# Optimization experiments

Hardware: AMD Instinct MI355X
Metric: run time of the kernel (lower is better)

## Reference

```python
"""Hybrid decoder residual block (DEPTH layers) with a macaron SwiGLU pair around a gated
parallel token mixer (multi-scale causal pooling || multi-head latent attention) and a
4-head cross-attention into fixed memory tokens.

Per layer l (pre-RMSNorm everywhere):
  h = h + 1/2 * SwiGLU_1(RMSNorm(h))
  u = RMSNorm(h); z = u @ W_in   (one combined projection, columns split into
      [pool channels | MLA q-latent | MLA kv-latent | shared rope key | gate_pool | gate_mla])
  A = multi-scale causal pooling mixer on the pool channels (4 groups, windows 2/4/8/16)
  B = multi-head latent attention (low-rank q/kv, decoupled shared rotary key, QK-norm)
  h = h + (sigmoid(gate_pool) * (A @ W_pa) + sigmoid(gate_mla) * (B @ W_pb)) @ W_out
  h = h + CrossAttn(RMSNorm(h), RMSNorm(mem))  (4 heads, QK-norm)
  h = h + 1/2 * SwiGLU_2(RMSNorm(h))
Inputs: x (BATCH, SEQ, D_MODEL) f32, mem (BATCH, 256, D_MODEL) f32,
        positions (BATCH, SEQ) int32, per-layer weights stacked on a leading DEPTH axis.
Output: (BATCH, SEQ, D_MODEL).
"""
import jax, jax.numpy as jnp
from jax import lax
import numpy as np

D_MODEL = 4096
BATCH = 2
SEQ = 8192
DEPTH = 1

MEM_LEN = 256
D_FF = 11008
POOL_WINDOWS = (2, 4, 8, 16)
N_POOL_GROUPS = len(POOL_WINDOWS)
POOL_GROUP = D_MODEL // 8
POOL_WIDTH = POOL_GROUP * N_POOL_GROUPS
MLA_HEADS = D_MODEL // 256
Q_LORA = D_MODEL // 4
KV_LORA = 512
QK_NOPE = 128
QK_ROPE = 64
V_HEAD = 128
QK_HEAD = QK_NOPE + QK_ROPE
MLA_WIDTH = MLA_HEADS * V_HEAD
X_HEADS = 4
X_HEAD_DIM = 128
X_WIDTH = X_HEADS * X_HEAD_DIM
ROPE_THETA = 10000.0
EPS = 1e-6
Q_BLOCK = 128
IN_SPLITS = (POOL_WIDTH, Q_LORA, KV_LORA, QK_ROPE, D_MODEL, D_MODEL)
IN_WIDTH = sum(IN_SPLITS)


def rmsnorm(x, g):
    xf = x.astype(jnp.float32)
    y = xf * lax.rsqrt(jnp.mean(xf * xf, axis=-1, keepdims=True) + EPS)
    return (y * g.astype(jnp.float32)).astype(x.dtype)


def rope_tables(positions):
    half = QK_ROPE // 2
    inv = 1.0 / (ROPE_THETA ** (jnp.arange(half, dtype=jnp.float32) * (2.0 / QK_ROPE)))
    ang = positions.astype(jnp.float32)[:, :, None] * inv[None, None, :]
    return jnp.cos(ang)[:, :, None, :], jnp.sin(ang)[:, :, None, :]


def apply_rope(x, cos, sin):
    x1, x2 = jnp.split(x.astype(jnp.float32), 2, axis=-1)
    return jnp.concatenate([x1 * cos - x2 * sin, x2 * cos + x1 * sin], axis=-1).astype(x.dtype)


def swiglu(x, w_gu, w_down):
    g, u = jnp.split(x @ w_gu, 2, axis=-1)
    return (jax.nn.silu(g) * u) @ w_down


def causal_multiscale_pool(p, w_pool, pool_scale):
    B, S, _ = p.shape
    t = jnp.arange(S)
    outs = []
    for g, w in zip(jnp.split(p.astype(jnp.float32), N_POOL_GROUPS, axis=-1), POOL_WINDOWS):
        c = jnp.cumsum(g, axis=1)
        c_lag = jnp.pad(c, ((0, 0), (w, 0), (0, 0)))[:, :S]
        cnt = jnp.minimum(t + 1, w).astype(jnp.float32)[None, :, None]
        outs.append((c - c_lag) / cnt - g)
    mixed = jnp.stack(outs, axis=2).astype(p.dtype)
    mixed = jnp.einsum('bsgc,gcd->bsgd', mixed, w_pool)
    return mixed.reshape(B, S, POOL_WIDTH) * pool_scale


def causal_attention(q, k, v):
    B, H, S, Dk = q.shape
    nb = S // Q_BLOCK
    qb = q.reshape(B, H, nb, Q_BLOCK, Dk).transpose(2, 0, 1, 3, 4)
    kpos = jnp.arange(S)
    scale = Dk ** -0.5

    def one_block(args):
        qi, i = args
        s = jnp.einsum('bhqd,bhkd->bhqk', qi, k).astype(jnp.float32) * scale
        qpos = i * Q_BLOCK + jnp.arange(Q_BLOCK)
        s = jnp.where(kpos[None, :] <= qpos[:, None], s, -jnp.inf)
        pr = jax.nn.softmax(s, axis=-1).astype(v.dtype)
        return jnp.einsum('bhqk,bhkd->bhqd', pr, v)

    out = lax.map(one_block, (qb, jnp.arange(nb)))
    return out.transpose(1, 2, 0, 3, 4).reshape(B, H, S, v.shape[-1])


def setup_inputs(seed: int = 0) -> dict:
    key = jax.random.key(seed)
    ks = iter(jax.random.split(key, 40))

    def w(shape, fan_in):
        return jax.random.normal(next(ks), shape, jnp.float32) * (fan_in ** -0.5)

    def gain(n):
        return 1.0 + 0.02 * jax.random.normal(next(ks), (DEPTH, n), jnp.float32)

    L = DEPTH
    x = jax.random.normal(next(ks), (BATCH, SEQ, D_MODEL), jnp.float32)
    mem = jax.random.normal(next(ks), (BATCH, MEM_LEN, D_MODEL), jnp.float32)
    offset = jax.random.randint(next(ks), (BATCH, 1), 0, 1024, dtype=jnp.int32)
    positions = offset + jnp.arange(SEQ, dtype=jnp.int32)[None, :]
    return {
        "x": x, "mem": mem, "positions": positions,
        "ffn1_norm": gain(D_MODEL),
        "ffn1_w_gu": w((L, D_MODEL, 2 * D_FF), D_MODEL),
        "ffn1_w_down": w((L, D_FF, D_MODEL), D_FF),
        "mix_norm": gain(D_MODEL),
        "w_in": w((L, D_MODEL, IN_WIDTH), D_MODEL),
        "w_pool": w((L, N_POOL_GROUPS, POOL_GROUP, POOL_GROUP), POOL_GROUP),
        "pool_scale": gain(POOL_WIDTH),
        "q_latent_norm": gain(Q_LORA),
        "kv_latent_norm": gain(KV_LORA),
        "w_uq": w((L, Q_LORA, MLA_HEADS * QK_HEAD), Q_LORA),
        "w_ukv": w((L, KV_LORA, MLA_HEADS * (QK_NOPE + V_HEAD)), KV_LORA),
        "q_nope_norm": gain(QK_NOPE),
        "k_nope_norm": gain(QK_NOPE),
        "q_rope_norm": gain(QK_ROPE),
        "k_rope_norm": gain(QK_ROPE),
        "w_branch_pool": w((L, POOL_WIDTH, D_MODEL), POOL_WIDTH),
        "w_branch_mla": w((L, MLA_WIDTH, D_MODEL), MLA_WIDTH),
        "w_out": w((L, D_MODEL, D_MODEL), D_MODEL),
        "x_norm": gain(D_MODEL),
        "mem_norm": gain(D_MODEL),
        "w_xq": w((L, D_MODEL, X_WIDTH), D_MODEL),
        "w_xkv": w((L, D_MODEL, 2 * X_WIDTH), D_MODEL),
        "xq_norm": gain(X_HEAD_DIM),
        "xk_norm": gain(X_HEAD_DIM),
        "w_xo": w((L, X_WIDTH, D_MODEL), X_WIDTH),
        "ffn2_norm": gain(D_MODEL),
        "ffn2_w_gu": w((L, D_MODEL, 2 * D_FF), D_MODEL),
        "ffn2_w_down": w((L, D_FF, D_MODEL), D_FF),
    }


def reference(x, mem, positions, ffn1_norm, ffn1_w_gu, ffn1_w_down, mix_norm, w_in, w_pool,
              pool_scale, q_latent_norm, kv_latent_norm, w_uq, w_ukv, q_nope_norm, k_nope_norm,
              q_rope_norm, k_rope_norm, w_branch_pool, w_branch_mla, w_out, x_norm, mem_norm,
              w_xq, w_xkv, xq_norm, xk_norm, w_xo, ffn2_norm, ffn2_w_gu, ffn2_w_down):
    B, S, _ = x.shape
    M = mem.shape[1]
    cos, sin = rope_tables(positions)
    split_idx = [int(v) for v in np.cumsum(IN_SPLITS)[:-1]]
    h = x
    for l in range(DEPTH):
        h = h + 0.5 * swiglu(rmsnorm(h, ffn1_norm[l]), ffn1_w_gu[l], ffn1_w_down[l])

        u = rmsnorm(h, mix_norm[l])
        z_pool, z_q, z_kv, z_kr, g_pool, g_mla = jnp.split(u @ w_in[l], split_idx, axis=-1)

        a_out = causal_multiscale_pool(z_pool, w_pool[l], pool_scale[l])

        c_q = rmsnorm(z_q, q_latent_norm[l])
        q = (c_q @ w_uq[l]).reshape(B, S, MLA_HEADS, QK_HEAD)
        q_nope = rmsnorm(q[..., :QK_NOPE], q_nope_norm[l])
        q_rope = apply_rope(rmsnorm(q[..., QK_NOPE:], q_rope_norm[l]), cos, sin)
        c_kv = rmsnorm(z_kv, kv_latent_norm[l])
        kv = (c_kv @ w_ukv[l]).reshape(B, S, MLA_HEADS, QK_NOPE + V_HEAD)
        k_nope = rmsnorm(kv[..., :QK_NOPE], k_nope_norm[l])
        v = kv[..., QK_NOPE:]
        k_rope = apply_rope(rmsnorm(z_kr, k_rope_norm[l])[:, :, None, :], cos, sin)
        q_full = jnp.concatenate([q_nope, q_rope], axis=-1)
        k_full = jnp.concatenate([k_nope, jnp.broadcast_to(k_rope, (B, S, MLA_HEADS, QK_ROPE))], axis=-1)
        attn = causal_attention(q_full.transpose(0, 2, 1, 3), k_full.transpose(0, 2, 1, 3),
                                v.transpose(0, 2, 1, 3))
        b_out = attn.transpose(0, 2, 1, 3).reshape(B, S, MLA_WIDTH)

        merged = (jax.nn.sigmoid(g_pool) * (a_out @ w_branch_pool[l])
                  + jax.nn.sigmoid(g_mla) * (b_out @ w_branch_mla[l]))
        h = h + merged @ w_out[l]

        uq = rmsnorm(h, x_norm[l])
        mn = rmsnorm(mem, mem_norm[l])
        xq = rmsnorm((uq @ w_xq[l]).reshape(B, S, X_HEADS, X_HEAD_DIM), xq_norm[l])
        xk, xv = jnp.split(mn @ w_xkv[l], 2, axis=-1)
        xk = rmsnorm(xk.reshape(B, M, X_HEADS, X_HEAD_DIM), xk_norm[l])
        xv = xv.reshape(B, M, X_HEADS, X_HEAD_DIM)
        s = jnp.einsum('bshd,bmhd->bhsm', xq, xk).astype(jnp.float32) * (X_HEAD_DIM ** -0.5)
        pr = jax.nn.softmax(s, axis=-1).astype(xv.dtype)
        xo = jnp.einsum('bhsm,bmhd->bshd', pr, xv).reshape(B, S, X_WIDTH)
        h = h + xo @ w_xo[l]

        h = h + 0.5 * swiglu(rmsnorm(h, ffn2_norm[l]), ffn2_w_gu[l], ffn2_w_down[l])
    return h
```

## Files before the change

### kernel.hip

```cpp
#include <hip/hip_runtime.h>
#include <cstdio>
#include <cstdint>

#ifndef MK_ONE_LAUNCH
#define MK_ONE_LAUNCH 1
#endif

#define LAS __attribute__((address_space(3)))
#define GAS __attribute__((address_space(1)))
typedef unsigned short bf16_t;
typedef short bf16x8 __attribute__((ext_vector_type(8)));
typedef short s16x4 __attribute__((ext_vector_type(4)));
typedef float f32x2 __attribute__((ext_vector_type(2)));
typedef float f32x4 __attribute__((ext_vector_type(4)));
typedef float f32x16 __attribute__((ext_vector_type(16)));
typedef unsigned u32x2 __attribute__((ext_vector_type(2)));
typedef unsigned u32x4 __attribute__((ext_vector_type(4)));

constexpr int D = 4096, SEQ = 8192, M = 16384, MMEM = 512, FF = 11008;
constexpr int ZW = 12032;
constexpr int Z_ZP = 0, Z_ZQ = 2048, Z_ZKV = 3072, Z_GP = 3584, Z_GM = 7680, Z_KR = 11776;
constexpr int NH = 16, QW = 3072, KVW = 4096, AW = 2048;
constexpr float EPS = 1e-6f;
constexpr float LOG2E = 1.4426950408889634f;
constexpr float QSCALE = 0.07216878364870323f * LOG2E;
constexpr float XSCALE = 0.08838834764831845f * LOG2E;

constexpr size_t MiB = 1u << 20;
constexpr size_t WS_CTL = 0, CTL_ZERO_BYTES = 1 * MiB;
constexpr size_t WS_WGU = 1 * MiB, WS_WDN = 173 * MiB, WS_WIN = 259 * MiB, WS_WPOOL = 353 * MiB, WS_WUQ = 355 * MiB, WS_WUKV = 361 * MiB,
                 WS_WBP = 365 * MiB, WS_WBM = 381 * MiB, WS_WOUT = 397 * MiB, WS_WXQ = 429 * MiB, WS_WXKV = 433 * MiB, WS_WXO = 441 * MiB;
constexpr size_t WS_XN = 445 * MiB, WS_MN = 573 * MiB, WS_XKV = 577 * MiB, WS_XKB = 579 * MiB, WS_XVB = 579 * MiB + 512 * 1024;
constexpr size_t WS_R = 580 * MiB;
constexpr size_t WS_HID = WS_R, WS_Z = WS_R, WS_CQ = WS_R + 376 * MiB, WS_CKV = WS_R + 408 * MiB, WS_KR = WS_R + 424 * MiB, WS_PM = WS_R + 426 * MiB,
                 WS_Q = WS_R + 490 * MiB, WS_KV = WS_R + 586 * MiB, WS_AO = WS_R + 714 * MiB, WS_BO = WS_R + 778 * MiB, WS_END = WS_R + 842 * MiB;
constexpr size_t WS_XQP = WS_R, WS_XO = WS_R + 64 * MiB;
constexpr int CW_BAR = 4096;

constexpr int RING_BYTES = 131072, LDSCTL_OFF = RING_BYTES, MISC_OFF = LDSCTL_OFF + 320, LDS_BYTES = 147456;

__device__ __forceinline__ unsigned cvt_pk_bf16(float lo, float hi) { unsigned r; asm volatile("v_cvt_pk_bf16_f32 %0, %1, %2" : "=v"(r) : "v"(lo), "v"(hi)); return r; }
__device__ __forceinline__ float bf_lo(unsigned u) { return __builtin_bit_cast(float, u << 16); }
__device__ __forceinline__ float bf_hi(unsigned u) { return __builtin_bit_cast(float, u & 0xffff0000u); }
__device__ __forceinline__ float sigmoidf_(float x) { return __builtin_amdgcn_rcpf(1.0f + __builtin_amdgcn_exp2f(-x * LOG2E)); }

namespace pg8 {
constexpr int BM = 256, BK = 64, HALF = 128, HTB = HALF * BK * 2, STAGE_BYTES = 8 * HTB, NXCD = 8, WGM = 8;
__host__ __device__ __forceinline__ int lds_byte(int r, int c) { const int st = (r >> 4) * 2 + (c >> 5), rr = r & 15, cc = c & 31, ob = rr * 64 + cc * 2; return st * 1024 + (ob ^ (((ob >> 9) & 1) << 5)); }
__host__ __device__ __forceinline__ void stage_rc(int b, int& R, int& C) { const int st = b / 1024, sb = b % 1024, swz = sb ^ (((sb >> 9) & 1) << 5); R = (st >> 1) * 16 + swz / 64; C = (st & 1) * 32 + (swz % 64) / 2; }
__host__ __device__ __forceinline__ int perm32(int rho) { const int n = rho >> 4, i = rho & 15; return 8 * (i >> 2) + 4 * n + (i & 3); }

struct Unit { int pm, pn; };
struct Gemm { const bf16_t* A; const bf16_t* Bt; int lda, ldb, K; int ashift, astride, bmask, bstride; };
__device__ __forceinline__ Gemm mk_gemm(const bf16_t* A, const bf16_t* Bt, int lda, int ldb, int K) { Gemm g; g.A = A; g.Bt = Bt; g.lda = lda; g.ldb = ldb; g.K = K; g.ashift = 30; g.astride = 0; g.bmask = 0x7fffffff; g.bstride = 0; return g; }

struct StaticOrder {
    int nM, nN, nwg, G, c;
    __host__ __device__ void init(int nM_, int nN_, int G_, int c_) { nM = nM_; nN = nN_; nwg = nM * nN; G = G_; c = c_; }
    __host__ __device__ bool next(int i, Unit& u) const {
        const long L = (long)i * G + c; if (L >= nwg) return false;
        int wgid = (int)L; { const int q = nwg / NXCD, r = nwg % NXCD, xcd = wgid % NXCD, off = wgid / NXCD; wgid = (xcd < r ? xcd * (q + 1) : r * (q + 1) + (xcd - r) * q) + off; }
        const int nig = WGM * nN, gid = wgid / nig, fm = gid * WGM, gsz = (nM - fm) < WGM ? (nM - fm) : WGM;
        u.pm = fm + ((wgid % nig) % gsz); u.pn = (wgid % nig) / gsz; return true;
    }
};

struct EpiSwiGLU {
    static constexpr bool PERM = true;
    bf16_t* H; int ldh;
    __device__ __forceinline__ void operator()(const f32x4 (&acc)[2][2][4][2], const Unit& u, int wr, int wc, int fr, int fq) const {
        const int row0 = u.pm * BM + wr * 64 + fr, col0 = u.pn * HALF + wc * 32 + 8 * fq;
#pragma unroll
        for (int ai = 0; ai < 2; ++ai)
#pragma unroll
            for (int m = 0; m < 4; ++m) {
                float h[8];
#pragma unroll
                for (int n = 0; n < 2; ++n)
#pragma unroll
                    for (int e = 0; e < 4; ++e) { const float g = acc[ai][0][m][n][e], up = acc[ai][1][m][n][e]; h[n * 4 + e] = g * sigmoidf_(g) * up; }
                u32x4 w; w.x = cvt_pk_bf16(h[0], h[1]); w.y = cvt_pk_bf16(h[2], h[3]); w.z = cvt_pk_bf16(h[4], h[5]); w.w = cvt_pk_bf16(h[6], h[7]);
                *(u32x4*)(H + (size_t)(row0 + ai * HALF + m * 16) * ldh + col0) = w; }
    }
};
struct EpiResF32 {
    static constexpr bool PERM = false;
    const float* base; float* out; int ldc; float alpha;
    __device__ __forceinline__ void operator()(const f32x4 (&acc)[2][2][4][2], const Unit& u, int wr, int wc, int fr, int fq) const {
        const int row0 = u.pm * BM + wr * 64 + fr, col0 = u.pn * BM + wc * 32 + 4 * fq;
#pragma unroll
        for (int ai = 0; ai < 2; ++ai)
#pragma unroll
            for (int m = 0; m < 4; ++m) { const size_t off = (size_t)(row0 + ai * HALF + m * 16) * ldc + col0;
#pragma unroll
                for (int bj = 0; bj < 2; ++bj)
#pragma unroll
                    for (int n = 0; n < 2; ++n) { const f32x4 b = *(const f32x4*)(base + off + bj * HALF + n * 16); *(f32x4*)(out + off + bj * HALF + n * 16) = b + acc[ai][bj][m][n] * alpha; } }
    }
};
struct EpiBf16S {
    static constexpr bool PERM = true;
    bf16_t* O; int ldc; const float* colscale;
    __device__ __forceinline__ void operator()(const f32x4 (&acc)[2][2][4][2], const Unit& u, int wr, int wc, int fr, int fq) const {
        const int row0 = u.pm * BM + wr * 64 + fr, col0 = u.pn * BM + wc * 32 + 8 * fq;
        f32x4 sv[2][2];
#pragma unroll
        for (int bj = 0; bj < 2; ++bj)
#pragma unroll
            for (int n = 0; n < 2; ++n) sv[bj][n] = colscale ? *(const f32x4*)(colscale + col0 + bj * HALF + 4 * n) : (f32x4){1.f, 1.f, 1.f, 1.f};
#pragma unroll
        for (int ai = 0; ai < 2; ++ai)
#pragma unroll
            for (int m = 0; m < 4; ++m) { bf16_t* rowp = O + (size_t)(row0 + ai * HALF + m * 16) * ldc + col0;
#pragma unroll
                for (int bj = 0; bj < 2; ++bj) { const f32x4 v0 = acc[ai][bj][m][0] * sv[bj][0], v1 = acc[ai][bj][m][1] * sv[bj][1];
                    u32x4 w; w.x = cvt_pk_bf16(v0[0], v0[1]); w.y = cvt_pk_bf16(v0[2], v0[3]); w.z = cvt_pk_bf16(v1[0], v1[1]); w.w = cvt_pk_bf16(v1[2], v1[3]);
                    *(u32x4*)(rowp + bj * HALF) = w; } }
    }
};
template <bool ADD> struct EpiMerge {
    static constexpr bool PERM = true;
    bf16_t* O; int ldc; const bf16_t* gate; int ldg;
    __device__ __forceinline__ void operator()(const f32x4 (&acc)[2][2][4][2], const Unit& u, int wr, int wc, int fr, int fq) const {
        const int row0 = u.pm * BM + wr * 64 + fr, col0 = u.pn * BM + wc * 32 + 8 * fq;
#pragma unroll
        for (int ai = 0; ai < 2; ++ai)
#pragma unroll
            for (int m = 0; m < 4; ++m) { const size_t r = (size_t)(row0 + ai * HALF + m * 16);
#pragma unroll
                for (int bj = 0; bj < 2; ++bj) {
                    const u32x4 gv = *(const u32x4*)(gate + r * ldg + col0 + bj * HALF);
                    u32x4 ov = (u32x4){0u, 0u, 0u, 0u}; if (ADD) ov = *(const u32x4*)(O + r * ldc + col0 + bj * HALF);
                    const f32x4 a0 = acc[ai][bj][m][0], a1 = acc[ai][bj][m][1];
                    float v[8];
                    v[0] = sigmoidf_(bf_lo(gv.x)) * a0[0]; v[1] = sigmoidf_(bf_hi(gv.x)) * a0[1]; v[2] = sigmoidf_(bf_lo(gv.y)) * a0[2]; v[3] = sigmoidf_(bf_hi(gv.y)) * a0[3];
                    v[4] = sigmoidf_(bf_lo(gv.z)) * a1[0]; v[5] = sigmoidf_(bf_hi(gv.z)) * a1[1]; v[6] = sigmoidf_(bf_lo(gv.w)) * a1[2]; v[7] = sigmoidf_(bf_hi(gv.w)) * a1[3];
                    if (ADD) { v[0] += bf_lo(ov.x); v[1] += bf_hi(ov.x); v[2] += bf_lo(ov.y); v[3] += bf_hi(ov.y); v[4] += bf_lo(ov.z); v[5] += bf_hi(ov.z); v[6] += bf_lo(ov.w); v[7] += bf_hi(ov.w); }
                    u32x4 w; w.x = cvt_pk_bf16(v[0], v[1]); w.y = cvt_pk_bf16(v[2], v[3]); w.z = cvt_pk_bf16(v[4], v[5]); w.w = cvt_pk_bf16(v[6], v[7]);
                    *(u32x4*)(O + r * ldc + col0 + bj * HALF) = w; } }
    }
};
struct EpiF32Split {
    static constexpr bool PERM = false;
    float* O; int ldc; int tmask, tshift; size_t sstride;
    __device__ __forceinline__ void operator()(const f32x4 (&acc)[2][2][4][2], const Unit& u, int wr, int wc, int fr, int fq) const {
        float* base = O + (size_t)(u.pn >> tshift) * sstride;
        const int row0 = u.pm * BM + wr * 64 + fr, col0 = (u.pn & tmask) * BM + wc * 32 + 4 * fq;
#pragma unroll
        for (int ai = 0; ai < 2; ++ai)
#pragma unroll
            for (int m = 0; m < 4; ++m) { float* rowp = base + (size_t)(row0 + ai * HALF + m * 16) * ldc + col0;
#pragma unroll
                for (int bj = 0; bj < 2; ++bj)
#pragma unroll
                    for (int n = 0; n < 2; ++n) *(f32x4*)(rowp + bj * HALF + n * 16) = acc[ai][bj][m][n]; }
    }
};

template <class Epi, class Sched, bool ALIGN_EPI = true>
__device__ __forceinline__ void gemm_phase(LAS unsigned char* lds, const Gemm g, const Sched& S, const Epi& E) {
    int tid = threadIdx.x; asm volatile("" : "+v"(tid));
    const int wid = __builtin_amdgcn_readfirstlane(tid >> 6), lane = tid & 63, wr = wid >> 2, wc = wid & 3, fr = lane & 15, fq = lane >> 4;
    const int K = g.K, nt = K / BK;
    unsigned voffA[2], voffB[2];
#pragma unroll
    for (int i = 0; i < 2; ++i) { int R, C; stage_rc(tid * 16 + i * 8192, R, C); const int Rb = Epi::PERM ? ((R & ~31) + perm32(R & 31)) : R;
        voffA[i] = (unsigned)(R * g.lda + C) * 2u; voffB[i] = (unsigned)(Rb * g.ldb + C) * 2u; }
    const size_t kstep = (size_t)(BK * 2);
    const size_t hstepA = (size_t)HALF * g.lda * 2, hstepB = (size_t)HALF * g.ldb * 2;
    const unsigned ldsw = (unsigned)wid * 1024u;
    const int aoff = lds_byte(wr * 64 + fr, fq * 8), boff = lds_byte(wc * 32 + fr, fq * 8);
#define PG8_SA(b, h) (((b) * 2 + (h)) * HTB)
#define PG8_SB(b, h) ((4 + (b) * 2 + (h)) * HTB)
#define PG8_STAGE(bufoff, gbase, voff) do { _Pragma("unroll") for (int _i = 0; _i < 2; ++_i) \
        __builtin_amdgcn_global_load_lds((const unsigned*)((const char*)(gbase) + (voff)[_i]), (LAS unsigned*)(lds + (bufoff) + ldsw + _i * 8192), 16, 0, 0); } while (0)
#define PG8_LDA(dst, b, h) do { _Pragma("unroll") for (int m = 0; m < 4; ++m) _Pragma("unroll") for (int k = 0; k < 2; ++k) dst[m][k] = *(const LAS bf16x8*)(lds + PG8_SA(b, h) + aoff + m * 2048 + k * 1024); } while (0)
#define PG8_LDB(dst, b, h) do { _Pragma("unroll") for (int n = 0; n < 2; ++n) _Pragma("unroll") for (int k = 0; k < 2; ++k) dst[n][k] = *(const LAS bf16x8*)(lds + PG8_SB(b, h) + boff + n * 2048 + k * 1024); } while (0)
#define PG8_MMA(ai, bj, At, Bt) do { __builtin_amdgcn_s_setprio(1); _Pragma("unroll") for (int m = 0; m < 4; ++m) _Pragma("unroll") for (int n = 0; n < 2; ++n) _Pragma("unroll") for (int k = 0; k < 2; ++k) \
        acc[ai][bj][m][n] = __builtin_amdgcn_mfma_f32_16x16x32_bf16(Bt[n][k], At[m][k], acc[ai][bj][m][n], 0, 0, 0); __builtin_amdgcn_s_setprio(0); } while (0)
#define PG8_WAIT_V(n) asm volatile("s_waitcnt vmcnt(" #n ")" ::: "memory")
#define PG8_WAIT_L(n) asm volatile("s_waitcnt lgkmcnt(" #n ")" ::: "memory")
#define PG8_BAR __builtin_amdgcn_s_barrier()
#define PG8_SCHED __builtin_amdgcn_sched_barrier(0)
#define PG8_APTR(u) ((const char*)g.A + ((size_t)(u).pm * BM * g.lda + (size_t)((u).pn >> g.ashift) * g.astride) * 2)
#define PG8_BPTR(u) ((const char*)g.Bt + ((size_t)((u).pn & g.bmask) * BM * g.ldb + (size_t)((u).pn >> g.ashift) * g.bstride) * 2)
    Unit cur, nxt; int ui = 0;
    if (!S.next(0, cur)) return;
    f32x4 acc[2][2][4][2];
#pragma unroll
    for (int a = 0; a < 2; ++a)
#pragma unroll
        for (int b = 0; b < 2; ++b)
#pragma unroll
            for (int m = 0; m < 4; ++m)
#pragma unroll
                for (int n = 0; n < 2; ++n) acc[a][b][m][n] = (f32x4){0.f, 0.f, 0.f, 0.f};
    bf16x8 At[4][2], B0[2][2], B1[2][2];
    const char* cA = PG8_APTR(cur); const char* cB = PG8_BPTR(cur);
    PG8_STAGE(PG8_SB(0, 0), cB, voffB); PG8_STAGE(PG8_SB(0, 1), cB + hstepB, voffB); PG8_STAGE(PG8_SA(0, 0), cA, voffA); PG8_STAGE(PG8_SA(0, 1), cA + hstepA, voffA);
    if (wr == 1) PG8_BAR;
    PG8_WAIT_V(2); PG8_BAR;
    PG8_STAGE(PG8_SB(1, 0), cB + kstep, voffB); PG8_STAGE(PG8_SA(1, 0), cA + kstep, voffA); PG8_STAGE(PG8_SB(1, 1), cB + hstepB + kstep, voffB);
    PG8_WAIT_V(6); PG8_BAR;
    for (;;) {
        const bool has_next = S.next(ui + 1, nxt);
        const char* nA = has_next ? PG8_APTR(nxt) : cA; const char* nB = has_next ? PG8_BPTR(nxt) : cB;
        for (int t = 0; t < nt; t += 2) {
            const bool last = (t == nt - 2);
            const char* a1 = cA + (size_t)(t + 1) * kstep;
            const char* a2 = last ? nA : cA + (size_t)(t + 2) * kstep; const char* b2 = last ? nB : cB + (size_t)(t + 2) * kstep;
            const char* a3 = a2 + kstep; const char* b3 = b2 + kstep;
            PG8_LDB(B0, 0, 0); PG8_LDB(B1, 0, 1); PG8_SCHED; PG8_LDA(At, 0, 0); PG8_STAGE(PG8_SA(1, 1), a1 + hstepA, voffA);
            PG8_WAIT_V(8); PG8_WAIT_L(0); PG8_BAR; PG8_MMA(0, 0, At, B0); PG8_MMA(0, 1, At, B1); PG8_BAR; PG8_SCHED;
            PG8_LDA(At, 0, 1); PG8_STAGE(PG8_SB(0, 0), b2, voffB); PG8_STAGE(PG8_SB(0, 1), b2 + hstepB, voffB); PG8_STAGE(PG8_SA(0, 0), a2, voffA);
            PG8_WAIT_V(8); PG8_WAIT_L(0); PG8_BAR; PG8_MMA(1, 0, At, B0); PG8_MMA(1, 1, At, B1); PG8_BAR; PG8_SCHED;
            PG8_LDB(B0, 1, 0); PG8_LDB(B1, 1, 1); PG8_SCHED; PG8_LDA(At, 1, 0); PG8_STAGE(PG8_SA(0, 1), a2 + hstepA, voffA);
            PG8_WAIT_V(8); PG8_WAIT_L(0); PG8_BAR; PG8_MMA(0, 0, At, B0); PG8_MMA(0, 1, At, B1); PG8_BAR; PG8_SCHED;
            PG8_LDA(At, 1, 1); PG8_STAGE(PG8_SB(1, 0), b3, voffB); PG8_STAGE(PG8_SB(1, 1), b3 + hstepB, voffB); PG8_STAGE(PG8_SA(1, 0), a3, voffA);
            PG8_WAIT_V(8); PG8_WAIT_L(0); PG8_BAR; PG8_MMA(1, 0, At, B0); PG8_MMA(1, 1, At, B1); PG8_BAR; PG8_SCHED;
        }
        if constexpr (ALIGN_EPI) { if (wr == 0) PG8_BAR; }
        E(acc, cur, wr, wc, fr, fq);
        if (!has_next) break;
#pragma unroll
        for (int a = 0; a < 2; ++a)
#pragma unroll
            for (int b = 0; b < 2; ++b)
#pragma unroll
                for (int m = 0; m < 4; ++m)
#pragma unroll
                    for (int n = 0; n < 2; ++n) acc[a][b][m][n] = (f32x4){0.f, 0.f, 0.f, 0.f};
        cur = nxt; cA = nA; cB = nB; ++ui;
        if constexpr (ALIGN_EPI) { if (wr == 1) PG8_BAR; }
    }
    PG8_WAIT_V(0);
    if constexpr (!ALIGN_EPI) { if (wr == 0) PG8_BAR; }
    PG8_BAR;
#undef PG8_SA
#undef PG8_SB
#undef PG8_STAGE
#undef PG8_LDA
#undef PG8_LDB
#undef PG8_MMA
#undef PG8_WAIT_V
#undef PG8_WAIT_L
#undef PG8_BAR
#undef PG8_SCHED
#undef PG8_APTR
#undef PG8_BPTR
}
}

namespace att {
constexpr int KVBLK = 64, QBLK = 32, NW = 8;
constexpr int SHM_V = KVBLK * 128 * 2;
constexpr float THR2 = 11.5f;
#define ATT_KSWZ(row, colB, KROW) ((row) * (KROW) + (colB))
#define ATT_SBAR() __builtin_amdgcn_sched_barrier(0)
__device__ __forceinline__ int crow(int r, int hi) { return (r & 3) + 8 * (r >> 2) + 4 * hi; }

__device__ __forceinline__ void partialSM(f32x16& p0, f32x16& p1, float& m_reg, float& mn, float& alpha) {
    float pmax = p0[0];
#pragma unroll
    for (int r = 1; r < 16; ++r) pmax = fmaxf(pmax, p0[r]);
#pragma unroll
    for (int r = 0; r < 16; ++r) pmax = fmaxf(pmax, p1[r]);
    { auto rr = __builtin_amdgcn_permlane32_swap(__float_as_uint(pmax), __float_as_uint(pmax), false, false);
      pmax = fmaxf(__uint_as_float(rr[0]), __uint_as_float(rr[1])); }
    if (__builtin_expect(__all(pmax - m_reg <= THR2), 1)) { mn = m_reg; alpha = 1.f; }
    else { mn = fmaxf(m_reg, pmax); alpha = __builtin_amdgcn_exp2f(m_reg - mn); m_reg = mn; }
#pragma unroll
    for (int r = 0; r < 16; ++r) p0[r] = p0[r] - mn;
#pragma unroll
    for (int r = 0; r < 16; ++r) p1[r] = p1[r] - mn;
#pragma unroll
    for (int r = 0; r < 16; ++r) p0[r] = __builtin_amdgcn_exp2f(p0[r]);
}
__device__ __forceinline__ void finishSM(f32x16& p0, f32x16& p1, float alpha, float& l_reg, bf16x8& pa0, bf16x8& pa1, bf16x8& pa2, bf16x8& pa3) {
#pragma unroll
    for (int r = 0; r < 16; ++r) p1[r] = __builtin_amdgcn_exp2f(p1[r]);
    float ps = 0;
#pragma unroll
    for (int r = 0; r < 16; ++r) ps += p0[r];
#pragma unroll
    for (int r = 0; r < 16; ++r) ps += p1[r];
    { auto rr = __builtin_amdgcn_permlane32_swap(__float_as_uint(ps), __float_as_uint(ps), false, false);
      ps = __uint_as_float(rr[0]) + __uint_as_float(rr[1]); }
    l_reg = l_reg * alpha + ps;
#define ATT_PK4(P, BASE, OUT) do { unsigned a0 = cvt_pk_bf16(P[BASE + 0], P[BASE + 1]), a1 = cvt_pk_bf16(P[BASE + 2], P[BASE + 3]);   \
    unsigned b0 = cvt_pk_bf16(P[BASE + 4], P[BASE + 5]), b1 = cvt_pk_bf16(P[BASE + 6], P[BASE + 7]);                              \
    auto r0 = __builtin_amdgcn_permlane32_swap(a0, b0, false, false); auto r1 = __builtin_amdgcn_permlane32_swap(a1, b1, false, false); \
    u32x4 w = {r0[0], r1[0], r0[1], r1[1]}; OUT = __builtin_bit_cast(bf16x8, w); } while (0)
    ATT_PK4(p0, 0, pa0); ATT_PK4(p0, 8, pa1); ATT_PK4(p1, 0, pa2); ATT_PK4(p1, 8, pa3);
#undef ATT_PK4
}
template <int DK> __device__ __forceinline__ void qkt(f32x16& p0, f32x16& p1, const char* Ks, const bf16x8* qr, int r32, int hi) {
    p0 = f32x16{}; p1 = f32x16{};
#pragma unroll
    for (int d0 = 0; d0 < DK / 16; ++d0) { const int cb = (d0 * 16 + hi * 8) * 2;
        const bf16x8 b0 = *reinterpret_cast<const bf16x8*>(Ks + ATT_KSWZ(r32, cb, DK * 2 + 16));
        const bf16x8 b1 = *reinterpret_cast<const bf16x8*>(Ks + ATT_KSWZ(32 + r32, cb, DK * 2 + 16));
        p0 = __builtin_amdgcn_mfma_f32_32x32x16_bf16(b0, qr[d0], p0, 0, 0, 0);
        p1 = __builtin_amdgcn_mfma_f32_32x32x16_bf16(b1, qr[d0], p1, 0, 0, 0); }
}
__device__ __forceinline__ void cmask(f32x16& p0, f32x16& p1, int t, int qrel, int hi) {
    const float ninf = -__builtin_inff();
#pragma unroll
    for (int r = 0; r < 16; ++r) { const int k0 = 64 * t + crow(r, hi); if (k0 > qrel) p0[r] = ninf; if (k0 + 32 > qrel) p1[r] = ninf; }
}
__device__ __forceinline__ int v_st(int k, int c) { const int kk = (k & ~0xC) | ((k & 4) << 1) | ((k & 8) >> 1); return ((kk >> 3) * 4 + (c >> 5)) * 512 + ((kk & 7) * 32 + (c & 31)) * 2; }
__device__ __forceinline__ int v_rd_base(int lane) { return ((lane & 3) << 3) | (((lane >> 2) & 3) << 6) | (((lane >> 4) & 1) << 5) | (((lane >> 5) & 1) << 8); }
constexpr int v_rd_off(int d0, int ks, int half) { return d0 * 512 + ks * 4096 + half * 2048; }
template <int OFF> __device__ __forceinline__ s16x4 tr_read(int vb) {
    s16x4 r; asm volatile("ds_read_b64_tr_b16 %0, %1 offset:%2" : "=&v"(r) : "v"(vb), "i"(OFF) : "memory"); return r;
}
template <int D0> __device__ __forceinline__ void pv_one(f32x16& od, int vb, bf16x8 pa0, bf16x8 pa1, bf16x8 pa2, bf16x8 pa3) {
    const s16x4 l0 = tr_read<v_rd_off(D0, 0, 0)>(vb), h0 = tr_read<v_rd_off(D0, 0, 1)>(vb), l1 = tr_read<v_rd_off(D0, 1, 0)>(vb), h1 = tr_read<v_rd_off(D0, 1, 1)>(vb);
    const s16x4 l2 = tr_read<v_rd_off(D0, 2, 0)>(vb), h2 = tr_read<v_rd_off(D0, 2, 1)>(vb), l3 = tr_read<v_rd_off(D0, 3, 0)>(vb), h3 = tr_read<v_rd_off(D0, 3, 1)>(vb);
    asm volatile("s_waitcnt lgkmcnt(0)" ::: "memory"); ATT_SBAR();
#define ATT_PK(L, H) (bf16x8){L[0], L[1], L[2], L[3], H[0], H[1], H[2], H[3]}
    od = __builtin_amdgcn_mfma_f32_32x32x16_bf16(pa0, ATT_PK(l0, h0), od, 0, 0, 0);
    od = __builtin_amdgcn_mfma_f32_32x32x16_bf16(pa1, ATT_PK(l1, h1), od, 0, 0, 0);
    od = __builtin_amdgcn_mfma_f32_32x32x16_bf16(pa2, ATT_PK(l2, h2), od, 0, 0, 0);
    od = __builtin_amdgcn_mfma_f32_32x32x16_bf16(pa3, ATT_PK(l3, h3), od, 0, 0, 0);
#undef ATT_PK
}
__device__ __forceinline__ void pv_d0(f32x16* o, int vb, bf16x8 pa0, bf16x8 pa1, bf16x8 pa2, bf16x8 pa3) {
    pv_one<0>(o[0], vb, pa0, pa1, pa2, pa3); pv_one<1>(o[1], vb, pa0, pa1, pa2, pa3); pv_one<2>(o[2], vb, pa0, pa1, pa2, pa3); pv_one<3>(o[3], vb, pa0, pa1, pa2, pa3);
}

template <int DK, bool CAUSAL>
__device__ __forceinline__ void attn_unit(const bf16x8 (&qr)[DK / 16], const bf16_t* __restrict__ Kn, int ldk, const bf16_t* __restrict__ Kr, int ldkr,
                                          const bf16_t* __restrict__ V, int ldv, bf16_t* __restrict__ O, int ldo, int NT, char* lds) {
    constexpr int KROW = DK * 2 + 16, SHM_K = KVBLK * KROW;
    int tid = threadIdx.x; asm volatile("" : "+v"(tid));
    const int wid = tid >> 6, lane = tid & 63, r32 = lane & 31, hi = lane >> 5;
    char* V_lds = lds; char* K_lds = lds + 2 * SHM_V;
    float* wsf = (float*)(lds + 2 * SHM_V + 2 * SHM_K) + wid * 64; float* li_l = wsf; float* al_l = wsf + 32;
    float m_reg = -1e30f, l_reg = 0; f32x16 o[4] = {};
    const int sr = tid >> 4, sc = (tid & 15) * 8, vst0 = v_st(sr, sc), vst1 = v_st(32 + sr, sc);
    const int rr = tid >> 3, rc = (tid & 7) * 8;
    const int vb0 = (int)(uintptr_t)V_lds + v_rd_base(lane);
    bf16x8 vs0, vs1, ks0, ks1, kr0;
#define SLOAD(k0) do { vs0 = *(const bf16x8*)(V + (size_t)((k0) + sr) * ldv + sc); vs1 = *(const bf16x8*)(V + (size_t)((k0) + 32 + sr) * ldv + sc); \
    ks0 = *(const bf16x8*)(Kn + (size_t)((k0) + sr) * ldk + sc); ks1 = *(const bf16x8*)(Kn + (size_t)((k0) + 32 + sr) * ldk + sc); \
    if constexpr (DK == 192) kr0 = *(const bf16x8*)(Kr + (size_t)((k0) + rr) * ldkr + rc); } while (0)
#define SWRITE(b) do { *(bf16x8*)(V_lds + (b) * SHM_V + vst0) = vs0; *(bf16x8*)(V_lds + (b) * SHM_V + vst1) = vs1; const int kc = sc * 2; \
    *(bf16x8*)(K_lds + (b) * SHM_K + ATT_KSWZ(sr, kc, KROW)) = ks0; *(bf16x8*)(K_lds + (b) * SHM_K + ATT_KSWZ(32 + sr, kc, KROW)) = ks1; \
    if constexpr (DK == 192) *(bf16x8*)(K_lds + (b) * SHM_K + ATT_KSWZ(rr, 256 + rc * 2, KROW)) = kr0; } while (0)
#define SWAIT() asm volatile("s_waitcnt vmcnt(0)" ::: "memory")
#define RESC(a) do { if (__any((a) < 1.f)) { if (hi == 0) al_l[r32] = (a); asm volatile("s_waitcnt lgkmcnt(0)" ::: "memory"); \
    _Pragma("unroll") for (int d = 0; d < 4; ++d) _Pragma("unroll") for (int r = 0; r < 16; ++r) o[d][r] *= al_l[crow(r, hi)]; } } while (0)
#define MASK(P0, P1, j) do { if (CAUSAL) { const int t_ = (j) - (NT - 4); if (t_ >= 0 && 64 * t_ + 63 > 32 * wid) cmask(P0, P1, t_, 32 * wid + r32, hi); } } while (0)
    f32x16 p0, p1; float mn, al; bf16x8 pa0, pa1, pa2, pa3;
    SLOAD(0); SWAIT(); SWRITE(0); __syncthreads();
#define ATT_STEP(j, b) do { \
        if ((j) + 1 < NT) SLOAD(((j) + 1) * KVBLK); ATT_SBAR(); \
        qkt<DK>(p0, p1, K_lds + (b) * SHM_K, qr, r32, hi); MASK(p0, p1, (j)); partialSM(p0, p1, m_reg, mn, al); RESC(al); \
        finishSM(p0, p1, al, l_reg, pa0, pa1, pa2, pa3); ATT_SBAR(); \
        pv_d0(o, vb0 + (b) * SHM_V, pa0, pa1, pa2, pa3); \
        if ((j) + 1 < NT) { SWAIT(); SWRITE((b) ^ 1); } \
        __syncthreads(); } while (0)
    for (int j = 0; j < NT; j += 2) { ATT_STEP(j, 0); ATT_STEP(j + 1, 1); }
#undef ATT_STEP
    if (hi == 0) li_l[r32] = l_reg; asm volatile("s_waitcnt lgkmcnt(0)" ::: "memory");
    float rli[16];
#pragma unroll
    for (int r = 0; r < 16; ++r) rli[r] = __builtin_amdgcn_rcpf(li_l[crow(r, hi)]);
    bf16_t* Ow = O + (size_t)(wid * QBLK) * ldo;
#pragma unroll
    for (int r = 0; r < 16; ++r) { const int orow = crow(r, hi);
#pragma unroll
        for (int d0 = 0; d0 < 4; ++d0) { const unsigned w = cvt_pk_bf16(o[d0][r] * rli[r], 0.f); Ow[(size_t)orow * ldo + d0 * 32 + r32] = (bf16_t)(w & 0xffffu); } }
    __syncthreads();
#undef SLOAD
#undef SWRITE
#undef SWAIT
#undef RESC
#undef MASK
}
}

#define XB_TMO      128
#define XB_XCNT(j)  (256  + 64 * (j))
#define XB_XSUB(j)  (1280 + 64 * (j))
#define XB_XGEN(j)  (2304 + 64 * (j))
#define XB_TOP      3328
#define XB_TOPGEN   3392
#define XCD_BAR_WORDS 3456
#define XB_SPIN_CAP (1u << 18)
__device__ __forceinline__ unsigned xb_ld(unsigned* p)              { return __hip_atomic_load(p, __ATOMIC_RELAXED, __HIP_MEMORY_SCOPE_AGENT); }
__device__ __forceinline__ unsigned xb_add(unsigned* p, unsigned v) { return __hip_atomic_fetch_add(p, v, __ATOMIC_RELAXED, __HIP_MEMORY_SCOPE_AGENT); }
__device__ __forceinline__ unsigned xb_xcc_id() { return (unsigned)__builtin_amdgcn_s_getreg((3 << 11) | 20) & 0xFu; }
#define XB_SPIN(cond, bar) do { unsigned _sp = 0; while (cond) { __builtin_amdgcn_s_sleep(1); \
    if ((++_sp & 255u) == 0u) { if (xb_ld(&(bar)[XB_TMO])) break; if (_sp > XB_SPIN_CAP) { atomicAdd(&(bar)[XB_TMO], 1u); break; } } } } while (0)
struct XcdBarrier { unsigned* bar; unsigned x; volatile LAS unsigned* st; };
__device__ __forceinline__ XcdBarrier xcd_barrier_post(unsigned* bar, volatile LAS unsigned* st) {
    XcdBarrier b; b.bar = bar; b.x = xb_xcc_id(); b.st = st;
    if (threadIdx.x == 0) (void)xb_add(&bar[XB_XCNT(b.x)], 1u);
    return b;
}
__device__ __forceinline__ void xcd_barrier_complete(unsigned* bar, unsigned x, unsigned& nloc, unsigned& nx) {
    const unsigned G = gridDim.x * gridDim.y * gridDim.z;
    unsigned sum, cnt, mine, sp = 0u;
    for (;;) {
        sum = 0u; cnt = 0u; mine = 0u;
#pragma unroll
        for (unsigned j = 0; j < 16; ++j) { const unsigned c = xb_ld(&bar[XB_XCNT(j)]); sum += c; cnt += (c > 0u) ? 1u : 0u; mine = (j == x) ? c : mine; }
        if (sum == G) break;
        __builtin_amdgcn_s_sleep(1);
        if ((++sp & 255u) == 0u) { if (xb_ld(&bar[XB_TMO])) break; if (sp > XB_SPIN_CAP) { atomicAdd(&bar[XB_TMO], 1u); break; } }
    }
    nloc = mine > 0u ? mine : 1u; nx = cnt > 0u ? cnt : 1u;
}
__device__ __forceinline__ void xcd_barrier(const XcdBarrier& b) {
    asm volatile("s_waitcnt vmcnt(0)" ::: "memory");
    __syncthreads();
    if (threadIdx.x == 0) {
        unsigned* bar = b.bar;
        __builtin_amdgcn_s_waitcnt(0);
        unsigned nloc = b.st[0], nx = b.st[1];
        if (nloc == 0u) { xcd_barrier_complete(bar, b.x, nloc, nx); b.st[0] = nloc; b.st[1] = nx; }
        const unsigned old = xb_add(&bar[XB_XSUB(b.x)], 1u);
        const unsigned gen = old / nloc;
        if (old + 1u == (gen + 1u) * nloc) {
            __builtin_amdgcn_fence(__ATOMIC_RELEASE, "agent");
            asm volatile("s_waitcnt vmcnt(0)" ::: "memory");
            const unsigned og = xb_add(&bar[XB_TOP], 1u);
            const unsigned tg = og / nx;
            if (og + 1u == (tg + 1u) * nx) xb_add(&bar[XB_TOPGEN], 1u);
            else XB_SPIN(xb_ld(&bar[XB_TOPGEN]) == tg, bar);
            __builtin_amdgcn_fence(__ATOMIC_ACQUIRE, "agent");
            xb_add(&bar[XB_XGEN(b.x)], 1u);
            asm volatile("s_waitcnt vmcnt(0)" ::: "memory");
        } else {
            XB_SPIN(xb_ld(&bar[XB_XGEN(b.x)]) == gen, bar);
            __builtin_amdgcn_fence(__ATOMIC_ACQUIRE, "agent");
            asm volatile("s_waitcnt vmcnt(0)" ::: "memory");
        }
    }
    __syncthreads();
}

constexpr int NWAVES = 8;
enum { I_X = 0, I_MEM, I_POS, I_F1N, I_F1GU, I_F1DN, I_MIXN, I_WIN, I_WPOOL, I_PSCALE, I_QLN, I_KVLN, I_WUQ, I_WUKV, I_QNN, I_KNN, I_QRN, I_KRN,
       I_WBP, I_WBM, I_WOUT, I_XNORM, I_MEMN, I_WXQ, I_WXKV, I_XQN, I_XKN, I_WXO, I_F2N, I_F2GU, I_F2DN, N_IN };
struct Params { const float* in[N_IN]; float* out; unsigned char* ws; int ph_lo, ph_hi; };
static_assert(sizeof(Params) == (N_IN + 2) * 8 + 8, "Params has no padding");


__constant__ float c_inv_freq[32] = {
    1.000000000e+00f, 7.498942018e-01f, 5.623413324e-01f, 4.216965139e-01f, 3.162277639e-01f, 2.371373922e-01f, 1.778279394e-01f, 1.333521456e-01f,
    1.000000015e-01f, 7.498941571e-02f, 5.623412877e-02f, 4.216964915e-02f, 3.162277862e-02f, 2.371373586e-02f, 1.778279431e-02f, 1.333521493e-02f,
    9.999999776e-03f, 7.498942316e-03f, 5.623413250e-03f, 4.216964822e-03f, 3.162277862e-03f, 2.371373819e-03f, 1.778279431e-03f, 1.333521446e-03f,
    1.000000047e-03f, 7.498941850e-04f, 5.623413017e-04f, 4.216965463e-04f, 3.162277862e-04f, 2.371373848e-04f, 1.778279402e-04f, 1.333521504e-04f};

#define LDS_WAIT() asm volatile("s_waitcnt lgkmcnt(0)" ::: "memory")
__device__ __forceinline__ float wave_sum(float v) {
#pragma unroll
    for (int o = 1; o < 64; o <<= 1) v += __shfl_xor(v, o);
    return v;
}
__device__ __forceinline__ unsigned f2bf(float f) { unsigned u = __builtin_bit_cast(unsigned, f); return (u + 0x7fffu + ((u >> 16) & 1u)) >> 16; }
__device__ __forceinline__ unsigned pk2(float lo, float hi) { return f2bf(lo) | (f2bf(hi) << 16); }

template <int MAP> __device__ __forceinline__ int dst_row_of(int n0) {
    if (MAP == 1) { const int isu = n0 >= FF, j = isu ? n0 - FF : n0; return (j >> 7) * 256 + isu * 128 + (j & 127); }
    if (MAP == 2) { if (n0 < 3584) return n0; if (n0 < 3648) return Z_KR + (n0 - 3584); if (n0 < 7744) return Z_GP + (n0 - 3648); return Z_GM + (n0 - 7744); }
    return n0;
}
template <int MAP> __device__ __forceinline__ void transpose_item(const float* W, int K, int N, bf16_t* WT, LAS float* scr, int item, int lane) {
    const int nblk = N / 32, kb = item / nblk, nb = item % nblk, k0 = 64 * kb, n0 = 32 * nb, d0 = dst_row_of<MAP>(n0);
#pragma unroll 8
    for (int i = 0; i < 32; ++i) { const int kk = 2 * i + (lane >> 5); scr[kk * 33 + (lane & 31)] = W[(size_t)(k0 + kk) * N + n0 + (lane & 31)]; }
    LDS_WAIT(); asm volatile("" ::: "memory");
    const int c = lane & 7;
#pragma unroll
    for (int j = 0; j < 4; ++j) { const int n = (lane >> 3) + 8 * j; const LAS float* s = scr + (8 * c) * 33 + n;
        u32x4 o; o.x = pk2(s[0 * 33], s[1 * 33]); o.y = pk2(s[2 * 33], s[3 * 33]); o.z = pk2(s[4 * 33], s[5 * 33]); o.w = pk2(s[6 * 33], s[7 * 33]);
        *(GAS u32x4*)(WT + (size_t)(d0 + n) * K + k0 + 8 * c) = o; }
    LDS_WAIT(); asm volatile("" ::: "memory");
}
__device__ __forceinline__ void rms_row_4096(const float* xrow, const float* gain, bf16_t* orow, int lane) {
    const f32x4* xr = (const f32x4*)xrow + lane * 2; const f32x4* gr = (const f32x4*)gain + lane * 2;
    f32x4 v[16]; float s = 0.f;
#pragma unroll
    for (int j = 0; j < 8; ++j) { v[2 * j] = xr[128 * j]; v[2 * j + 1] = xr[128 * j + 1];
        s += (v[2 * j].x * v[2 * j].x + v[2 * j].y * v[2 * j].y) + (v[2 * j].z * v[2 * j].z + v[2 * j].w * v[2 * j].w);
        s += (v[2 * j + 1].x * v[2 * j + 1].x + v[2 * j + 1].y * v[2 * j + 1].y) + (v[2 * j + 1].z * v[2 * j + 1].z + v[2 * j + 1].w * v[2 * j + 1].w); }
    const float rstd = rsqrtf(wave_sum(s) * (1.f / 4096.f) + EPS);
    u32x4* o16 = (u32x4*)orow + lane;
#pragma unroll
    for (int j = 0; j < 8; ++j) { const f32x4 g0 = gr[128 * j], g1 = gr[128 * j + 1]; const f32x4 a = v[2 * j] * rstd * g0, b = v[2 * j + 1] * rstd * g1;
        u32x4 w; w.x = cvt_pk_bf16(a.x, a.y); w.y = cvt_pk_bf16(a.z, a.w); w.z = cvt_pk_bf16(b.x, b.y); w.w = cvt_pk_bf16(b.z, b.w); o16[64 * j] = w; }
}
__device__ __forceinline__ void unpack8(const u32x4 v, float (&f)[8]) { f[0] = bf_lo(v.x); f[1] = bf_hi(v.x); f[2] = bf_lo(v.y); f[3] = bf_hi(v.y); f[4] = bf_lo(v.z); f[5] = bf_hi(v.z); f[6] = bf_lo(v.w); f[7] = bf_hi(v.w); }
__device__ __forceinline__ u32x4 pack8(const float (&f)[8]) { u32x4 w; w.x = cvt_pk_bf16(f[0], f[1]); w.y = cvt_pk_bf16(f[2], f[3]); w.z = cvt_pk_bf16(f[4], f[5]); w.w = cvt_pk_bf16(f[6], f[7]); return w; }

constexpr int N_PHASES = 19;

__global__ void __launch_bounds__(NWAVES * 64, 2) mk_fwd(Params P) {
    extern __shared__ __attribute__((aligned(16))) unsigned char lds_raw[];
#define LDSP ((LAS unsigned char*)lds_raw)
#define WSB (P.ws)
    unsigned* ctl = (unsigned*)(WSB + WS_CTL);
    for (int u = threadIdx.x; u < (LDS_BYTES - LDSCTL_OFF) / 4; u += NWAVES * 64) ((LAS unsigned*)(LDSP + LDSCTL_OFF))[u] = 0u;
    __syncthreads();
#if MK_ONE_LAUNCH
    (void)xcd_barrier_post(ctl + CW_BAR, (volatile LAS unsigned*)(LDSP + MISC_OFF) + 8);
#define GRID_BAR() do { XcdBarrier b_; b_.bar = (unsigned*)(WSB + WS_CTL) + CW_BAR; b_.x = xb_xcc_id(); b_.st = (volatile LAS unsigned*)((LAS unsigned char*)lds_raw + MISC_OFF) + 8; xcd_barrier(b_); } while (0)
    constexpr int lo = 0, hi = N_PHASES;
#else
#define GRID_BAR() do { } while (0)
    const int lo = P.ph_lo, hi = P.ph_hi;
#endif
#ifndef MK_PHASES
#define MK_PHASES 0x7ffff
#endif
#define IN(k) ((((MK_PHASES) >> (k)) & 1) && lo <= (k) && (k) < hi)
#define SEAM(k) do { if (IN(k) && IN((k) + 1)) GRID_BAR(); } while (0)
#define PHASE_IDS() int tid_ = threadIdx.x; asm volatile("" : "+v"(tid_)); const int lane = tid_ & 63, wave_ = __builtin_amdgcn_readfirstlane(tid_ >> 6); \
    const int G_ = gridDim.x, vcu_ = (G_ % 8 == 0) ? ((int)blockIdx.x % 8) * (G_ / 8) + (int)blockIdx.x / 8 : (int)blockIdx.x, gw = vcu_ * NWAVES + wave_, NGW = G_ * NWAVES; (void)gw; (void)NGW; (void)lane; (void)vcu_; (void)wave_

#define WGU ((bf16_t*)(WSB + WS_WGU))
#define WDN ((bf16_t*)(WSB + WS_WDN))
#define WIN ((bf16_t*)(WSB + WS_WIN))
#define WPOOL ((bf16_t*)(WSB + WS_WPOOL))
#define WUQ ((bf16_t*)(WSB + WS_WUQ))
#define WUKV ((bf16_t*)(WSB + WS_WUKV))
#define WBP ((bf16_t*)(WSB + WS_WBP))
#define WBM ((bf16_t*)(WSB + WS_WBM))
#define WOUT ((bf16_t*)(WSB + WS_WOUT))
#define WXQ ((bf16_t*)(WSB + WS_WXQ))
#define WXKV ((bf16_t*)(WSB + WS_WXKV))
#define WXO ((bf16_t*)(WSB + WS_WXO))
#define XN ((bf16_t*)(WSB + WS_XN))
#define MN ((bf16_t*)(WSB + WS_MN))
#define XKV ((float*)(WSB + WS_XKV))
#define XKB ((bf16_t*)(WSB + WS_XKB))
#define XVB ((bf16_t*)(WSB + WS_XVB))
#define HID ((bf16_t*)(WSB + WS_HID))
#define Z ((bf16_t*)(WSB + WS_Z))
#define CQ ((bf16_t*)(WSB + WS_CQ))
#define CKV ((bf16_t*)(WSB + WS_CKV))
#define KR ((bf16_t*)(WSB + WS_KR))
#define PM ((bf16_t*)(WSB + WS_PM))
#define QB ((bf16_t*)(WSB + WS_Q))
#define KVB ((bf16_t*)(WSB + WS_KV))
#define AO ((bf16_t*)(WSB + WS_AO))
#define BO ((bf16_t*)(WSB + WS_BO))
#define MG XN
#define XQP ((float*)(WSB + WS_XQP))
#define XO ((bf16_t*)(WSB + WS_XO))
#define OUT (P.out)

#define TRANSPOSE_JOB(MAP, SRC, KK, NN, DST) { const int nit = ((KK) / 64) * ((NN) / 32); if (r < nit) { transpose_item<MAP>((SRC), (KK), (NN), (DST), scr, r, lane); continue; } r -= nit; }

    if (IN(0)) {
        PHASE_IDS();
        LAS float* scr = (LAS float*)(LDSP + wave_ * 16384);
        constexpr int TOT = (D / 64) * (2 * FF / 32) + (FF / 64) * (D / 32) + (D / 64) * (11840 / 32) + (2048 / 64) * (512 / 32) + (1024 / 64) * (3072 / 32) + (512 / 64) * (4096 / 32)
                          + 2 * (2048 / 64) * (4096 / 32) + (4096 / 64) * (4096 / 32) + (4096 / 64) * (512 / 32) + (4096 / 64) * (1024 / 32) + (512 / 64) * (4096 / 32);
        for (int it = gw; it < TOT; it += NGW) {
            int r = it;
            TRANSPOSE_JOB(1, P.in[I_F1GU], D, 2 * FF, WGU)
            TRANSPOSE_JOB(0, P.in[I_F1DN], FF, D, WDN)
            TRANSPOSE_JOB(2, P.in[I_WIN], D, 11840, WIN)
            TRANSPOSE_JOB(0, P.in[I_WPOOL], 2048, 512, WPOOL)
            TRANSPOSE_JOB(0, P.in[I_WUQ], 1024, 3072, WUQ)
            TRANSPOSE_JOB(0, P.in[I_WUKV], 512, 4096, WUKV)
            TRANSPOSE_JOB(0, P.in[I_WBP], 2048, 4096, WBP)
            TRANSPOSE_JOB(0, P.in[I_WBM], 2048, 4096, WBM)
            TRANSPOSE_JOB(0, P.in[I_WOUT], 4096, 4096, WOUT)
            TRANSPOSE_JOB(0, P.in[I_WXQ], 4096, 512, WXQ)
            TRANSPOSE_JOB(0, P.in[I_WXKV], 4096, 1024, WXKV)
            TRANSPOSE_JOB(0, P.in[I_WXO], 512, 4096, WXO)
        }
        { u32x4* zp = (u32x4*)(WIN + (size_t)11840 * D); const int n16 = 192 * D * 2 / 16; for (int i = gw * 64 + lane; i < n16; i += NGW * 64) zp[i] = (u32x4){0u, 0u, 0u, 0u}; }
        for (int m = gw; m < M; m += NGW) rms_row_4096(P.in[I_X] + (size_t)m * D, P.in[I_F1N], XN + (size_t)m * D, lane);
        for (int m = gw; m < MMEM; m += NGW) rms_row_4096(P.in[I_MEM] + (size_t)m * D, P.in[I_MEMN], MN + (size_t)m * D, lane);
    }
    SEAM(0);
    if (IN(1)) {
        pg8::Gemm g = pg8::mk_gemm(XN, WGU, D, D, D); pg8::StaticOrder S; S.init(M / 256, FF / 128, (int)gridDim.x, (int)blockIdx.x);
        pg8::EpiSwiGLU E{HID, FF};
        pg8::gemm_phase(LDSP, g, S, E);
    }
    SEAM(1);
    if (IN(2)) {
        pg8::Gemm g = pg8::mk_gemm(HID, WDN, FF, FF, FF); pg8::StaticOrder S; S.init(M / 256, D / 256, (int)gridDim.x, (int)blockIdx.x);
        pg8::EpiResF32 E{P.in[I_X], OUT, D, 0.5f};
        pg8::gemm_phase(LDSP, g, S, E);
    }
    SEAM(2);
    if (IN(3)) {
        PHASE_IDS();
        for (int m = gw; m < M; m += NGW) rms_row_4096(OUT + (size_t)m * D, P.in[I_MIXN], XN + (size_t)m * D, lane);
        LAS float* scr = (LAS float*)(LDSP + wave_ * 16384);
        constexpr int TOT = (D / 64) * (2 * FF / 32) + (FF / 64) * (D / 32);
        for (int it = gw; it < TOT; it += NGW) {
            int r = it;
            TRANSPOSE_JOB(1, P.in[I_F2GU], D, 2 * FF, WGU)
            TRANSPOSE_JOB(0, P.in[I_F2DN], FF, D, WDN)
        }
    }
    SEAM(3);
    if (IN(4)) {
        { pg8::Gemm g = pg8::mk_gemm(XN, WIN, D, D, D); pg8::StaticOrder S; S.init(M / 256, ZW / 256, (int)gridDim.x, (int)blockIdx.x);
          pg8::EpiBf16S E{Z, ZW, nullptr};
          pg8::gemm_phase(LDSP, g, S, E); }
        { pg8::Gemm g = pg8::mk_gemm(MN, WXKV, D, D, D); pg8::StaticOrder S; S.init(MMEM / 256, 1024 / 256, (int)gridDim.x, (int)((blockIdx.x + 64u) % (unsigned)(int)gridDim.x));
          pg8::EpiF32Split E{XKV, 1024, 0x7fffffff, 30, 0};
          pg8::gemm_phase(LDSP, g, S, E); }
    }
    SEAM(4);
    if (IN(5)) {
        PHASE_IDS();
        const float* gq = P.in[I_QLN]; const float* gkv = P.in[I_KVLN]; const float* gkr = P.in[I_KRN]; const int* pos = (const int*)P.in[I_POS];
        for (int m = gw; m < M; m += NGW) {
            const bf16_t* zr = Z + (size_t)m * ZW;
            {
                float a[8], b[8]; unpack8(*(const u32x4*)(zr + Z_ZQ + lane * 8), a); unpack8(*(const u32x4*)(zr + Z_ZQ + 512 + lane * 8), b);
                float s = 0.f;
#pragma unroll
                for (int e = 0; e < 8; ++e) s += a[e] * a[e] + b[e] * b[e];
                const float rstd = rsqrtf(wave_sum(s) * (1.f / 1024.f) + EPS);
#pragma unroll
                for (int e = 0; e < 8; ++e) { a[e] *= rstd * gq[lane * 8 + e]; b[e] *= rstd * gq[512 + lane * 8 + e]; }
                *(u32x4*)(CQ + (size_t)m * 1024 + lane * 8) = pack8(a); *(u32x4*)(CQ + (size_t)m * 1024 + 512 + lane * 8) = pack8(b); }
            {
                float a[8]; unpack8(*(const u32x4*)(zr + Z_ZKV + lane * 8), a);
                float s = 0.f;
#pragma unroll
                for (int e = 0; e < 8; ++e) s += a[e] * a[e];
                const float rstd = rsqrtf(wave_sum(s) * (1.f / 512.f) + EPS);
#pragma unroll
                for (int e = 0; e < 8; ++e) a[e] *= rstd * gkv[lane * 8 + e];
                *(u32x4*)(CKV + (size_t)m * 512 + lane * 8) = pack8(a); }
            {
                const float x = bf_lo((unsigned)zr[Z_KR + lane]);
                const float rstd = rsqrtf(wave_sum(x * x) * (1.f / 64.f) + EPS);
                const float y = x * rstd * gkr[lane], yp = __shfl_xor(y, 32);
                const float ang = (float)pos[m] * c_inv_freq[lane & 31], cs = cosf(ang), sn = sinf(ang);
                const float o = (lane < 32) ? (y * cs - yp * sn) : (y * cs + yp * sn);
                KR[(size_t)m * 64 + lane] = (bf16_t)f2bf(o); }
            {
                const int t = m & (SEQ - 1);
#pragma unroll
                for (int g = 0; g < 4; ++g) { const int w = 2 << g; float acc[8], own[8];
                    unpack8(*(const u32x4*)(zr + Z_ZP + g * 512 + lane * 8), own);
#pragma unroll
                    for (int e = 0; e < 8; ++e) acc[e] = own[e];
                    const int nb = t < (w - 1) ? t : (w - 1);
                    for (int j = 1; j <= nb; ++j) { float v[8]; unpack8(*(const u32x4*)(zr - (size_t)j * ZW + Z_ZP + g * 512 + lane * 8), v);
#pragma unroll
                        for (int e = 0; e < 8; ++e) acc[e] += v[e]; }
                    const float inv = 1.0f / (float)(nb + 1);
#pragma unroll
                    for (int e = 0; e < 8; ++e) acc[e] = acc[e] * inv - own[e];
                    *(u32x4*)(PM + (size_t)m * 2048 + g * 512 + lane * 8) = pack8(acc); } }
        }
    }
    SEAM(5);
    if (IN(6)) {
        { pg8::Gemm g = pg8::mk_gemm(CQ, WUQ, 1024, 1024, 1024); pg8::StaticOrder S; S.init(M / 256, QW / 256, (int)gridDim.x, (int)blockIdx.x);
          pg8::EpiBf16S E{QB, QW, nullptr}; pg8::gemm_phase(LDSP, g, S, E); }
        { pg8::Gemm g = pg8::mk_gemm(CKV, WUKV, 512, 512, 512); pg8::StaticOrder S; S.init(M / 256, KVW / 256, (int)gridDim.x, (int)blockIdx.x);
          pg8::EpiBf16S E{KVB, KVW, nullptr}; pg8::gemm_phase(LDSP, g, S, E); }
        { pg8::Gemm g = pg8::mk_gemm(PM, WPOOL, 2048, 2048, 512); g.ashift = 1; g.astride = 512; g.bmask = 1; g.bstride = 512;
          pg8::StaticOrder S; S.init(M / 256, AW / 256, (int)gridDim.x, (int)blockIdx.x);
          pg8::EpiBf16S E{AO, AW, P.in[I_PSCALE]}; pg8::gemm_phase(LDSP, g, S, E); }
    }
    SEAM(6);
    if (IN(7)) {
        PHASE_IDS();
        const float* gqn = P.in[I_QNN]; const float* gkn = P.in[I_KNN]; const float* gqr = P.in[I_QRN]; const int* pos = (const int*)P.in[I_POS];
        for (int m = gw; m < M; m += NGW) {
            const float ang = (float)pos[m] * c_inv_freq[lane & 31], cs = cosf(ang), sn = sinf(ang);
            const int sub = lane & 15;
#pragma unroll
            for (int it = 0; it < 4; ++it) { const int head = 4 * it + (lane >> 4);
                { bf16_t* p = QB + (size_t)m * QW + head * 192 + sub * 8; float a[8]; unpack8(*(const u32x4*)p, a); float s = 0.f;
#pragma unroll
                  for (int e = 0; e < 8; ++e) s += a[e] * a[e];
                  s += __shfl_xor(s, 1); s += __shfl_xor(s, 2); s += __shfl_xor(s, 4); s += __shfl_xor(s, 8);
                  const float rstd = rsqrtf(s * (1.f / 128.f) + EPS) * QSCALE;
#pragma unroll
                  for (int e = 0; e < 8; ++e) a[e] *= rstd * gqn[sub * 8 + e];
                  *(u32x4*)p = pack8(a); }
                { bf16_t* p = KVB + (size_t)m * KVW + head * 256 + sub * 8; float a[8]; unpack8(*(const u32x4*)p, a); float s = 0.f;
#pragma unroll
                  for (int e = 0; e < 8; ++e) s += a[e] * a[e];
                  s += __shfl_xor(s, 1); s += __shfl_xor(s, 2); s += __shfl_xor(s, 4); s += __shfl_xor(s, 8);
                  const float rstd = rsqrtf(s * (1.f / 128.f) + EPS);
#pragma unroll
                  for (int e = 0; e < 8; ++e) a[e] *= rstd * gkn[sub * 8 + e];
                  *(u32x4*)p = pack8(a); } }
            const int j8 = lane & 7;
#pragma unroll
            for (int it = 0; it < 2; ++it) { const int head = 8 * it + (lane >> 3);
                bf16_t* p = QB + (size_t)m * QW + head * 192 + 128 + j8 * 8; float a[8]; unpack8(*(const u32x4*)p, a); float s = 0.f;
#pragma unroll
                for (int e = 0; e < 8; ++e) s += a[e] * a[e];
                s += __shfl_xor(s, 1); s += __shfl_xor(s, 2); s += __shfl_xor(s, 4);
                const float rstd = rsqrtf(s * (1.f / 64.f) + EPS);
                float o[8];
#pragma unroll
                for (int e = 0; e < 8; ++e) { const float y = a[e] * rstd * gqr[j8 * 8 + e], yp = __shfl_xor(y, 4); const int i = 8 * (j8 & 3) + e;
                    const float c = __shfl(cs, i), sv = __shfl(sn, i); o[e] = ((j8 < 4) ? (y * c - yp * sv) : (y * c + yp * sv)) * QSCALE; }
                *(u32x4*)p = pack8(o); }
        }
    }
    SEAM(7);
    if (IN(8)) {
        PHASE_IDS();
        const int r32 = lane & 31, hi5 = lane >> 5;
        for (int item = vcu_; item < 512; item += (int)gridDim.x) {
            const int bh = item >> 4, x = item & 15, b = bh >> 4, h = bh & 15;
#pragma unroll 1
            for (int half = 0; half < 2; ++half) {
                const int qb = half ? 31 - x : x;
                const size_t row0 = (size_t)b * SEQ + (size_t)qb * 256;
                bf16x8 qr[12];
                const bf16_t* Qw = QB + (row0 + wave_ * 32 + r32) * QW + h * 192 + hi5 * 8;
#pragma unroll
                for (int d0 = 0; d0 < 12; ++d0) qr[d0] = *(const bf16x8*)(Qw + d0 * 16);
                att::attn_unit<192, true>(qr, KVB + (size_t)b * SEQ * KVW + h * 256, KVW, KR + (size_t)b * SEQ * 64, 64, KVB + (size_t)b * SEQ * KVW + h * 256 + 128, KVW,
                                          BO + row0 * AW + h * 128, AW, 4 * (qb + 1), (char*)lds_raw);
            }
        }
    }
    SEAM(8);
    if (IN(9)) {
        pg8::Gemm g = pg8::mk_gemm(AO, WBP, AW, AW, AW); pg8::StaticOrder S; S.init(M / 256, D / 256, (int)gridDim.x, (int)blockIdx.x);
        pg8::EpiMerge<false> E{MG, D, Z + Z_GP, ZW}; pg8::gemm_phase(LDSP, g, S, E);
    }
    SEAM(9);
    if (IN(10)) {
        pg8::Gemm g = pg8::mk_gemm(BO, WBM, AW, AW, AW); pg8::StaticOrder S; S.init(M / 256, D / 256, (int)gridDim.x, (int)blockIdx.x);
        pg8::EpiMerge<true> E{MG, D, Z + Z_GM, ZW}; pg8::gemm_phase(LDSP, g, S, E);
    }
    SEAM(10);
    if (IN(11)) {
        pg8::Gemm g = pg8::mk_gemm(MG, WOUT, D, D, D); pg8::StaticOrder S; S.init(M / 256, D / 256, (int)gridDim.x, (int)blockIdx.x);
        pg8::EpiResF32 E{OUT, OUT, D, 1.0f}; pg8::gemm_phase(LDSP, g, S, E);
    }
    SEAM(11);
    if (IN(12)) {
        PHASE_IDS();
        for (int m = gw; m < M; m += NGW) rms_row_4096(OUT + (size_t)m * D, P.in[I_XNORM], XN + (size_t)m * D, lane);
        const float* gxk = P.in[I_XKN];
        for (int m = gw; m < MMEM; m += NGW) {
            const float* kr = XKV + (size_t)m * 1024 + lane * 8; const float* vr = kr + 512;
            const f32x4 k0 = *(const f32x4*)kr, k1 = *(const f32x4*)(kr + 4), v0 = *(const f32x4*)vr, v1 = *(const f32x4*)(vr + 4);
            float s = (k0.x * k0.x + k0.y * k0.y) + (k0.z * k0.z + k0.w * k0.w) + (k1.x * k1.x + k1.y * k1.y) + (k1.z * k1.z + k1.w * k1.w);
            s += __shfl_xor(s, 1); s += __shfl_xor(s, 2); s += __shfl_xor(s, 4); s += __shfl_xor(s, 8);
            const float rstd = rsqrtf(s * (1.f / 128.f) + EPS); const int c = (lane & 15) * 8;
            float a[8] = {k0.x * rstd * gxk[c], k0.y * rstd * gxk[c + 1], k0.z * rstd * gxk[c + 2], k0.w * rstd * gxk[c + 3], k1.x * rstd * gxk[c + 4], k1.y * rstd * gxk[c + 5], k1.z * rstd * gxk[c + 6], k1.w * rstd * gxk[c + 7]};
            float bb[8] = {v0.x, v0.y, v0.z, v0.w, v1.x, v1.y, v1.z, v1.w};
            *(u32x4*)(XKB + (size_t)m * 512 + lane * 8) = pack8(a); *(u32x4*)(XVB + (size_t)m * 512 + lane * 8) = pack8(bb);
        }
    }
    SEAM(12);
    if (IN(13)) {
        pg8::Gemm g = pg8::mk_gemm(XN, WXQ, D, D, 2048); g.ashift = 1; g.astride = 2048; g.bmask = 1; g.bstride = 2048;
        pg8::StaticOrder S; S.init(M / 256, 4, (int)gridDim.x, (int)blockIdx.x);
        pg8::EpiF32Split E{XQP, 512, 1, 1, (size_t)M * 512}; pg8::gemm_phase(LDSP, g, S, E);
    }
    SEAM(13);
    if (IN(14)) {
        PHASE_IDS();
        const int r32 = lane & 31, hi5 = lane >> 5; const float* gxq = P.in[I_XQN];
        for (int item = vcu_; item < 256; item += (int)gridDim.x) {
            const int bh = item >> 5, qb = item & 31, b = bh >> 2, h = bh & 3;
            const size_t row0 = (size_t)b * SEQ + (size_t)qb * 256;
            bf16x8 qr[8];
            { const float* q0 = XQP + (row0 + wave_ * 32 + r32) * 512 + h * 128 + hi5 * 8; const float* q1 = q0 + (size_t)M * 512;
              f32x4 qa[8], qbv[8]; float s = 0.f;
#pragma unroll
              for (int d0 = 0; d0 < 8; ++d0) { qa[d0] = *(const f32x4*)(q0 + d0 * 16) + *(const f32x4*)(q1 + d0 * 16); qbv[d0] = *(const f32x4*)(q0 + d0 * 16 + 4) + *(const f32x4*)(q1 + d0 * 16 + 4);
                  s += (qa[d0].x * qa[d0].x + qa[d0].y * qa[d0].y) + (qa[d0].z * qa[d0].z + qa[d0].w * qa[d0].w) + (qbv[d0].x * qbv[d0].x + qbv[d0].y * qbv[d0].y) + (qbv[d0].z * qbv[d0].z + qbv[d0].w * qbv[d0].w); }
              s += __shfl_xor(s, 32);
              const float rstd = rsqrtf(s * (1.f / 128.f) + EPS) * XSCALE;
#pragma unroll
              for (int d0 = 0; d0 < 8; ++d0) { const float* gp = gxq + d0 * 16 + hi5 * 8; const f32x4 g0 = *(const f32x4*)gp, g1 = *(const f32x4*)(gp + 4);
                  const f32x4 a = qa[d0] * rstd * g0, c = qbv[d0] * rstd * g1; u32x4 w; w.x = cvt_pk_bf16(a.x, a.y); w.y = cvt_pk_bf16(a.z, a.w); w.z = cvt_pk_bf16(c.x, c.y); w.w = cvt_pk_bf16(c.z, c.w);
                  qr[d0] = __builtin_bit_cast(bf16x8, w); } }
            att::attn_unit<128, false>(qr, XKB + (size_t)b * 256 * 512 + h * 128, 512, nullptr, 0, XVB + (size_t)b * 256 * 512 + h * 128, 512,
                                       XO + row0 * 512 + h * 128, 512, 4, (char*)lds_raw);
        }
    }
    SEAM(14);
    if (IN(15)) {
        pg8::Gemm g = pg8::mk_gemm(XO, WXO, 512, 512, 512); pg8::StaticOrder S; S.init(M / 256, D / 256, (int)gridDim.x, (int)blockIdx.x);
        pg8::EpiResF32 E{OUT, OUT, D, 1.0f}; pg8::gemm_phase(LDSP, g, S, E);
    }
    SEAM(15);
    if (IN(16)) {
        PHASE_IDS();
        for (int m = gw; m < M; m += NGW) rms_row_4096(OUT + (size_t)m * D, P.in[I_F2N], XN + (size_t)m * D, lane);
    }
    SEAM(16);
    if (IN(17)) {
        pg8::Gemm g = pg8::mk_gemm(XN, WGU, D, D, D); pg8::StaticOrder S; S.init(M / 256, FF / 128, (int)gridDim.x, (int)blockIdx.x);
        pg8::EpiSwiGLU E{HID, FF}; pg8::gemm_phase(LDSP, g, S, E);
    }
    SEAM(17);
    if (IN(18)) {
        pg8::Gemm g = pg8::mk_gemm(HID, WDN, FF, FF, FF); pg8::StaticOrder S; S.init(M / 256, D / 256, (int)gridDim.x, (int)blockIdx.x);
        pg8::EpiResF32 E{OUT, OUT, D, 0.5f}; pg8::gemm_phase(LDSP, g, S, E);
    }
#undef IN
#undef SEAM
#undef TRANSPOSE_JOB
}

extern "C" void kernel_launch(void* const* d_in, const int* in_sizes, int n_in, void* d_out, int out_size, void* d_ws, size_t ws_size, hipStream_t stream) {
    static int grid = 0;
    if (grid == 0) {
        if (n_in != N_IN || in_sizes[0] != M * D || out_size != M * D || ws_size < WS_END) {
            fprintf(stderr, "kernel_launch: unexpected shapes: n_in %d in0 %d out %d ws %zu (need %zu)\n", n_in, n_in > 0 ? in_sizes[0] : -1, out_size, ws_size, (size_t)WS_END); grid = -1; return; }
        int dev = 0, cus = 0;
        if (hipGetDevice(&dev) != hipSuccess || hipDeviceGetAttribute(&cus, hipDeviceAttributeMultiprocessorCount, dev) != hipSuccess) { grid = -1; return; }
        if (hipFuncSetAttribute((const void*)mk_fwd, hipFuncAttributeMaxDynamicSharedMemorySize, LDS_BYTES) != hipSuccess) { fprintf(stderr, "kernel_launch: hipFuncSetAttribute failed\n"); grid = -1; return; }
        int per_cu = 0;
        if (hipOccupancyMaxActiveBlocksPerMultiprocessor(&per_cu, (const void*)mk_fwd, NWAVES * 64, LDS_BYTES) != hipSuccess || per_cu < 1) { fprintf(stderr, "kernel_launch: occupancy query says %d\n", per_cu); }
        (void)hipGetLastError();
        grid = cus;
    }
    if (grid < 0) return;
    (void)hipMemsetAsync((char*)d_ws + WS_CTL, 0, CTL_ZERO_BYTES, stream);
    Params p{};
    for (int i = 0; i < N_IN; ++i) p.in[i] = (const float*)d_in[i];
    p.out = (float*)d_out; p.ws = (unsigned char*)d_ws;
#if MK_ONE_LAUNCH
    p.ph_lo = 0; p.ph_hi = N_PHASES;
    hipLaunchKernelGGL(mk_fwd, dim3(grid), dim3(NWAVES * 64), LDS_BYTES, stream, p);
#else
    for (int k = 0; k < N_PHASES; ++k) { p.ph_lo = k; p.ph_hi = k + 1; hipLaunchKernelGGL(mk_fwd, dim3(grid), dim3(NWAVES * 64), LDS_BYTES, stream, p); }
#endif
    const hipError_t le = hipPeekAtLastError();
    if (le != hipSuccess) fprintf(stderr, "kernel_launch: launch failed: %s\n", hipGetErrorName(le));
}
```

Measured before the change: 11.13 ms.

## Fuse RMSNorm into residual GEMM epilogues via deferred row sum-of-squares scaling

The three standalone RMSNorm row passes are removed. Each residual GEMM epilogue now writes the gain-scaled bf16 activation and atomically accumulates per-row sums of squares. The consuming GEMM epilogues then apply the reciprocal RMS per row, which cuts three grid barriers and three full activation read/write passes. The weight transpose is also widened to 64x64 tiles with vector nontemporal loads, and the cross-attention K/V normalisation is moved into an earlier phase. In exchange, normalisation happens after the bf16 matmul, which changes rounding, and the row sum buffers rely on atomics into workspace that must start at zero.

```diff
diff --git a/kernel.hip b/kernel.hip
--- a/kernel.hip
+++ b/kernel.hip
@@ -34,10 +34,11 @@
 constexpr size_t WS_R = 580 * MiB;
 constexpr size_t WS_HID = WS_R, WS_Z = WS_R, WS_CQ = WS_R + 376 * MiB, WS_CKV = WS_R + 408 * MiB, WS_KR = WS_R + 424 * MiB, WS_PM = WS_R + 426 * MiB,
                  WS_Q = WS_R + 490 * MiB, WS_KV = WS_R + 586 * MiB, WS_AO = WS_R + 714 * MiB, WS_BO = WS_R + 778 * MiB, WS_END = WS_R + 842 * MiB;
-constexpr size_t WS_XQP = WS_R, WS_XO = WS_R + 64 * MiB;
+constexpr size_t WS_XQP = WS_R, WS_XO = WS_R + 64 * MiB, WS_UQ = WS_R + 80 * MiB;
+constexpr size_t WS_SS = 64 * 1024;
 constexpr int CW_BAR = 4096;
 
-constexpr int RING_BYTES = 131072, LDSCTL_OFF = RING_BYTES, MISC_OFF = LDSCTL_OFF + 320, LDS_BYTES = 147456;
+constexpr int RING_BYTES = 131072, LDSCTL_OFF = 135168, MISC_OFF = LDSCTL_OFF + 320, LDS_BYTES = 147456;
 
 __device__ __forceinline__ unsigned cvt_pk_bf16(float lo, float hi) { unsigned r; asm volatile("v_cvt_pk_bf16_f32 %0, %1, %2" : "=v"(r) : "v"(lo), "v"(hi)); return r; }
 __device__ __forceinline__ float bf_lo(unsigned u) { return __builtin_bit_cast(float, u << 16); }
@@ -65,42 +66,52 @@
     }
 };
 
+__device__ __forceinline__ float row_rstd(const float* rowss, int row) { return rowss ? rsqrtf(rowss[row] * (1.f / 4096.f) + 1e-6f) : 1.f; }
 struct EpiSwiGLU {
     static constexpr bool PERM = true;
-    bf16_t* H; int ldh;
+    bf16_t* H; int ldh; const float* rowss;
     __device__ __forceinline__ void operator()(const f32x4 (&acc)[2][2][4][2], const Unit& u, int wr, int wc, int fr, int fq) const {
         const int row0 = u.pm * BM + wr * 64 + fr, col0 = u.pn * HALF + wc * 32 + 8 * fq;
 #pragma unroll
         for (int ai = 0; ai < 2; ++ai)
 #pragma unroll
             for (int m = 0; m < 4; ++m) {
+                const int row = row0 + ai * HALF + m * 16; const float rs = row_rstd(rowss, row);
                 float h[8];
 #pragma unroll
                 for (int n = 0; n < 2; ++n)
 #pragma unroll
-                    for (int e = 0; e < 4; ++e) { const float g = acc[ai][0][m][n][e], up = acc[ai][1][m][n][e]; h[n * 4 + e] = g * sigmoidf_(g) * up; }
+                    for (int e = 0; e < 4; ++e) { const float g = acc[ai][0][m][n][e] * rs, up = acc[ai][1][m][n][e] * rs; h[n * 4 + e] = g * sigmoidf_(g) * up; }
                 u32x4 w; w.x = cvt_pk_bf16(h[0], h[1]); w.y = cvt_pk_bf16(h[2], h[3]); w.z = cvt_pk_bf16(h[4], h[5]); w.w = cvt_pk_bf16(h[6], h[7]);
-                *(u32x4*)(H + (size_t)(row0 + ai * HALF + m * 16) * ldh + col0) = w; }
+                *(u32x4*)(H + (size_t)row * ldh + col0) = w; }
     }
 };
-struct EpiResF32 {
+template <bool NORM> struct EpiRes {
     static constexpr bool PERM = false;
-    const float* base; float* out; int ldc; float alpha;
+    const float* base; float* out; int ldc; float alpha; bf16_t* xn; const float* gain; float* rowss;
     __device__ __forceinline__ void operator()(const f32x4 (&acc)[2][2][4][2], const Unit& u, int wr, int wc, int fr, int fq) const {
         const int row0 = u.pm * BM + wr * 64 + fr, col0 = u.pn * BM + wc * 32 + 4 * fq;
+        f32x4 gv[2][2];
+        if (NORM) {
+#pragma unroll
+            for (int bj = 0; bj < 2; ++bj)
+#pragma unroll
+                for (int n = 0; n < 2; ++n) gv[bj][n] = *(const f32x4*)(gain + col0 + bj * HALF + n * 16); }
 #pragma unroll
         for (int ai = 0; ai < 2; ++ai)
 #pragma unroll
-            for (int m = 0; m < 4; ++m) { const size_t off = (size_t)(row0 + ai * HALF + m * 16) * ldc + col0;
+            for (int m = 0; m < 4; ++m) { const int row = row0 + ai * HALF + m * 16; const size_t off = (size_t)row * ldc + col0; float s = 0.f;
 #pragma unroll
                 for (int bj = 0; bj < 2; ++bj)
 #pragma unroll
-                    for (int n = 0; n < 2; ++n) { const f32x4 b = *(const f32x4*)(base + off + bj * HALF + n * 16); *(f32x4*)(out + off + bj * HALF + n * 16) = b + acc[ai][bj][m][n] * alpha; } }
+                    for (int n = 0; n < 2; ++n) { const f32x4 b = *(const f32x4*)(base + off + bj * HALF + n * 16); const f32x4 h = b + acc[ai][bj][m][n] * alpha; *(f32x4*)(out + off + bj * HALF + n * 16) = h;
+                        if (NORM) { s += (h.x * h.x + h.y * h.y) + (h.z * h.z + h.w * h.w); const f32x4 y = h * gv[bj][n]; u32x2 w; w.x = cvt_pk_bf16(y.x, y.y); w.y = cvt_pk_bf16(y.z, y.w); *(u32x2*)(xn + off + bj * HALF + n * 16) = w; } }
+                if (NORM) { s += __shfl_xor(s, 16); s += __shfl_xor(s, 32); if (fq == 0) atomicAdd(rowss + row, s); } }
     }
 };
 struct EpiBf16S {
     static constexpr bool PERM = true;
-    bf16_t* O; int ldc; const float* colscale;
+    bf16_t* O; int ldc; const float* colscale; const float* rowss;
     __device__ __forceinline__ void operator()(const f32x4 (&acc)[2][2][4][2], const Unit& u, int wr, int wc, int fr, int fq) const {
         const int row0 = u.pm * BM + wr * 64 + fr, col0 = u.pn * BM + wc * 32 + 8 * fq;
         f32x4 sv[2][2];
@@ -111,9 +122,9 @@
 #pragma unroll
         for (int ai = 0; ai < 2; ++ai)
 #pragma unroll
-            for (int m = 0; m < 4; ++m) { bf16_t* rowp = O + (size_t)(row0 + ai * HALF + m * 16) * ldc + col0;
-#pragma unroll
-                for (int bj = 0; bj < 2; ++bj) { const f32x4 v0 = acc[ai][bj][m][0] * sv[bj][0], v1 = acc[ai][bj][m][1] * sv[bj][1];
+            for (int m = 0; m < 4; ++m) { const int row = row0 + ai * HALF + m * 16; const float rs = row_rstd(rowss, row); bf16_t* rowp = O + (size_t)row * ldc + col0;
+#pragma unroll
+                for (int bj = 0; bj < 2; ++bj) { const f32x4 v0 = acc[ai][bj][m][0] * sv[bj][0] * rs, v1 = acc[ai][bj][m][1] * sv[bj][1] * rs;
                     u32x4 w; w.x = cvt_pk_bf16(v0[0], v0[1]); w.y = cvt_pk_bf16(v0[2], v0[3]); w.z = cvt_pk_bf16(v1[0], v1[1]); w.w = cvt_pk_bf16(v1[2], v1[3]);
                     *(u32x4*)(rowp + bj * HALF) = w; } }
     }
@@ -142,18 +153,18 @@
 };
 struct EpiF32Split {
     static constexpr bool PERM = false;
-    float* O; int ldc; int tmask, tshift; size_t sstride;
+    float* O; int ldc; int tmask, tshift; size_t sstride; const float* rowss;
     __device__ __forceinline__ void operator()(const f32x4 (&acc)[2][2][4][2], const Unit& u, int wr, int wc, int fr, int fq) const {
         float* base = O + (size_t)(u.pn >> tshift) * sstride;
         const int row0 = u.pm * BM + wr * 64 + fr, col0 = (u.pn & tmask) * BM + wc * 32 + 4 * fq;
 #pragma unroll
         for (int ai = 0; ai < 2; ++ai)
 #pragma unroll
-            for (int m = 0; m < 4; ++m) { float* rowp = base + (size_t)(row0 + ai * HALF + m * 16) * ldc + col0;
+            for (int m = 0; m < 4; ++m) { const int row = row0 + ai * HALF + m * 16; const float rs = row_rstd(rowss, row); float* rowp = base + (size_t)row * ldc + col0;
 #pragma unroll
                 for (int bj = 0; bj < 2; ++bj)
 #pragma unroll
-                    for (int n = 0; n < 2; ++n) *(f32x4*)(rowp + bj * HALF + n * 16) = acc[ai][bj][m][n]; }
+                    for (int n = 0; n < 2; ++n) *(f32x4*)(rowp + bj * HALF + n * 16) = acc[ai][bj][m][n] * rs; }
     }
 };
 
@@ -470,14 +481,18 @@
     return n0;
 }
 template <int MAP> __device__ __forceinline__ void transpose_item(const float* W, int K, int N, bf16_t* WT, LAS float* scr, int item, int lane) {
-    const int nblk = N / 32, kb = item / nblk, nb = item % nblk, k0 = 64 * kb, n0 = 32 * nb, d0 = dst_row_of<MAP>(n0);
-#pragma unroll 8
-    for (int i = 0; i < 32; ++i) { const int kk = 2 * i + (lane >> 5); scr[kk * 33 + (lane & 31)] = W[(size_t)(k0 + kk) * N + n0 + (lane & 31)]; }
+    const int nblk = N / 64, kb = item / nblk, nb = item % nblk, k0 = 64 * kb, n0 = 64 * nb, d0 = dst_row_of<MAP>(n0);
+    const int q = lane >> 4, l15 = lane & 15;
+    f32x4 v[16];
+#pragma unroll
+    for (int i = 0; i < 16; ++i) v[i] = __builtin_nontemporal_load((const f32x4*)(W + (size_t)(k0 + 4 * i + q) * N + n0 + l15 * 4));
+#pragma unroll
+    for (int i = 0; i < 16; ++i) { LAS float* s = scr + (4 * i + q) * 65 + l15 * 4; s[0] = v[i].x; s[1] = v[i].y; s[2] = v[i].z; s[3] = v[i].w; }
     LDS_WAIT(); asm volatile("" ::: "memory");
     const int c = lane & 7;
 #pragma unroll
-    for (int j = 0; j < 4; ++j) { const int n = (lane >> 3) + 8 * j; const LAS float* s = scr + (8 * c) * 33 + n;
-        u32x4 o; o.x = pk2(s[0 * 33], s[1 * 33]); o.y = pk2(s[2 * 33], s[3 * 33]); o.z = pk2(s[4 * 33], s[5 * 33]); o.w = pk2(s[6 * 33], s[7 * 33]);
+    for (int j = 0; j < 8; ++j) { const int n = (lane >> 3) + 8 * j; const LAS float* s = scr + (8 * c) * 65 + n;
+        u32x4 o; o.x = cvt_pk_bf16(s[0 * 65], s[1 * 65]); o.y = cvt_pk_bf16(s[2 * 65], s[3 * 65]); o.z = cvt_pk_bf16(s[4 * 65], s[5 * 65]); o.w = cvt_pk_bf16(s[6 * 65], s[7 * 65]);
         *(GAS u32x4*)(WT + (size_t)(d0 + n) * K + k0 + 8 * c) = o; }
     LDS_WAIT(); asm volatile("" ::: "memory");
 }
@@ -497,7 +512,13 @@
 __device__ __forceinline__ void unpack8(const u32x4 v, float (&f)[8]) { f[0] = bf_lo(v.x); f[1] = bf_hi(v.x); f[2] = bf_lo(v.y); f[3] = bf_hi(v.y); f[4] = bf_lo(v.z); f[5] = bf_hi(v.z); f[6] = bf_lo(v.w); f[7] = bf_hi(v.w); }
 __device__ __forceinline__ u32x4 pack8(const float (&f)[8]) { u32x4 w; w.x = cvt_pk_bf16(f[0], f[1]); w.y = cvt_pk_bf16(f[2], f[3]); w.z = cvt_pk_bf16(f[4], f[5]); w.w = cvt_pk_bf16(f[6], f[7]); return w; }
 
-constexpr int N_PHASES = 19;
+#ifndef RP_B
+#define RP_B 1
+#endif
+#ifndef RP_C
+#define RP_C 1
+#endif
+constexpr int N_PHASES = 16;
 
 __global__ void __launch_bounds__(NWAVES * 64, 2) mk_fwd(Params P) {
     extern __shared__ __attribute__((aligned(16))) unsigned char lds_raw[];
@@ -515,7 +536,7 @@
     const int lo = P.ph_lo, hi = P.ph_hi;
 #endif
 #ifndef MK_PHASES
-#define MK_PHASES 0x7ffff
+#define MK_PHASES 0xffff
 #endif
 #define IN(k) ((((MK_PHASES) >> (k)) & 1) && lo <= (k) && (k) < hi)
 #define SEAM(k) do { if (IN(k) && IN((k) + 1)) GRID_BAR(); } while (0)
@@ -552,15 +573,22 @@
 #define MG XN
 #define XQP ((float*)(WSB + WS_XQP))
 #define XO ((bf16_t*)(WSB + WS_XO))
+#define UQ ((bf16_t*)(WSB + WS_UQ))
+#define SS0 ((float*)(WSB + WS_SS))
+#define SS1 ((float*)(WSB + WS_SS) + M)
+#define SS2 ((float*)(WSB + WS_SS) + 2 * M)
 #define OUT (P.out)
 
-#define TRANSPOSE_JOB(MAP, SRC, KK, NN, DST) { const int nit = ((KK) / 64) * ((NN) / 32); if (r < nit) { transpose_item<MAP>((SRC), (KK), (NN), (DST), scr, r, lane); continue; } r -= nit; }
-
+#define TRANSPOSE_JOB(MAP, SRC, KK, NN, DST) { const int nit = ((KK) / 64) * ((NN) / 64); if (r < nit) { transpose_item<MAP>((SRC), (KK), (NN), (DST), scr, r, lane); continue; } r -= nit; }
+
+#if RP_C > 1
+    for (int rep_ = 0; rep_ < RP_C; ++rep_) { if (rep_) GRID_BAR();
+#endif
     if (IN(0)) {
         PHASE_IDS();
-        LAS float* scr = (LAS float*)(LDSP + wave_ * 16384);
-        constexpr int TOT = (D / 64) * (2 * FF / 32) + (FF / 64) * (D / 32) + (D / 64) * (11840 / 32) + (2048 / 64) * (512 / 32) + (1024 / 64) * (3072 / 32) + (512 / 64) * (4096 / 32)
-                          + 2 * (2048 / 64) * (4096 / 32) + (4096 / 64) * (4096 / 32) + (4096 / 64) * (512 / 32) + (4096 / 64) * (1024 / 32) + (512 / 64) * (4096 / 32);
+        LAS float* scr = (LAS float*)(LDSP + wave_ * 16896);
+        constexpr int TOT = (D / 64) * (2 * FF / 64) + (FF / 64) * (D / 64) + (D / 64) * (11840 / 64) + (2048 / 64) * (512 / 64) + (1024 / 64) * (3072 / 64) + (512 / 64) * (4096 / 64)
+                          + 2 * (2048 / 64) * (4096 / 64) + (4096 / 64) * (4096 / 64) + (4096 / 64) * (512 / 64) + (4096 / 64) * (1024 / 64) + (512 / 64) * (4096 / 64);
         for (int it = gw; it < TOT; it += NGW) {
             int r = it;
             TRANSPOSE_JOB(1, P.in[I_F1GU], D, 2 * FF, WGU)
@@ -580,41 +608,32 @@
         for (int m = gw; m < M; m += NGW) rms_row_4096(P.in[I_X] + (size_t)m * D, P.in[I_F1N], XN + (size_t)m * D, lane);
         for (int m = gw; m < MMEM; m += NGW) rms_row_4096(P.in[I_MEM] + (size_t)m * D, P.in[I_MEMN], MN + (size_t)m * D, lane);
     }
+#if RP_C > 1
+    }
+#endif
     SEAM(0);
     if (IN(1)) {
         pg8::Gemm g = pg8::mk_gemm(XN, WGU, D, D, D); pg8::StaticOrder S; S.init(M / 256, FF / 128, (int)gridDim.x, (int)blockIdx.x);
-        pg8::EpiSwiGLU E{HID, FF};
+        pg8::EpiSwiGLU E{HID, FF, nullptr};
         pg8::gemm_phase(LDSP, g, S, E);
     }
     SEAM(1);
     if (IN(2)) {
         pg8::Gemm g = pg8::mk_gemm(HID, WDN, FF, FF, FF); pg8::StaticOrder S; S.init(M / 256, D / 256, (int)gridDim.x, (int)blockIdx.x);
-        pg8::EpiResF32 E{P.in[I_X], OUT, D, 0.5f};
+        pg8::EpiRes<true> E{P.in[I_X], OUT, D, 0.5f, XN, P.in[I_MIXN], SS0};
         pg8::gemm_phase(LDSP, g, S, E);
     }
     SEAM(2);
     if (IN(3)) {
-        PHASE_IDS();
-        for (int m = gw; m < M; m += NGW) rms_row_4096(OUT + (size_t)m * D, P.in[I_MIXN], XN + (size_t)m * D, lane);
-        LAS float* scr = (LAS float*)(LDSP + wave_ * 16384);
-        constexpr int TOT = (D / 64) * (2 * FF / 32) + (FF / 64) * (D / 32);
-        for (int it = gw; it < TOT; it += NGW) {
-            int r = it;
-            TRANSPOSE_JOB(1, P.in[I_F2GU], D, 2 * FF, WGU)
-            TRANSPOSE_JOB(0, P.in[I_F2DN], FF, D, WDN)
-        }
+        { pg8::Gemm g = pg8::mk_gemm(XN, WIN, D, D, D); pg8::StaticOrder S; S.init(M / 256, ZW / 256, (int)gridDim.x, (int)blockIdx.x);
+          pg8::EpiBf16S E{Z, ZW, nullptr, SS0};
+          pg8::gemm_phase(LDSP, g, S, E); }
+        { pg8::Gemm g = pg8::mk_gemm(MN, WXKV, D, D, D); pg8::StaticOrder S; S.init(MMEM / 256, 1024 / 256, (int)gridDim.x, (int)((blockIdx.x + 64u) % (unsigned)(int)gridDim.x));
+          pg8::EpiF32Split E{XKV, 1024, 0x7fffffff, 30, 0, nullptr};
+          pg8::gemm_phase(LDSP, g, S, E); }
     }
     SEAM(3);
     if (IN(4)) {
-        { pg8::Gemm g = pg8::mk_gemm(XN, WIN, D, D, D); pg8::StaticOrder S; S.init(M / 256, ZW / 256, (int)gridDim.x, (int)blockIdx.x);
-          pg8::EpiBf16S E{Z, ZW, nullptr};
-          pg8::gemm_phase(LDSP, g, S, E); }
-        { pg8::Gemm g = pg8::mk_gemm(MN, WXKV, D, D, D); pg8::StaticOrder S; S.init(MMEM / 256, 1024 / 256, (int)gridDim.x, (int)((blockIdx.x + 64u) % (unsigned)(int)gridDim.x));
-          pg8::EpiF32Split E{XKV, 1024, 0x7fffffff, 30, 0};
-          pg8::gemm_phase(LDSP, g, S, E); }
-    }
-    SEAM(4);
-    if (IN(5)) {
         PHASE_IDS();
         const float* gq = P.in[I_QLN]; const float* gkv = P.in[I_KVLN]; const float* gkr = P.in[I_KRN]; const int* pos = (const int*)P.in[I_POS];
         for (int m = gw; m < M; m += NGW) {
@@ -660,19 +679,39 @@
                     for (int e = 0; e < 8; ++e) acc[e] = acc[e] * inv - own[e];
                     *(u32x4*)(PM + (size_t)m * 2048 + g * 512 + lane * 8) = pack8(acc); } }
         }
+        {
+            const float* gxk = P.in[I_XKN];
+            for (int m = gw; m < MMEM; m += NGW) {
+                const float* kr = XKV + (size_t)m * 1024 + lane * 8; const float* vr = kr + 512;
+                const f32x4 k0 = *(const f32x4*)kr, k1 = *(const f32x4*)(kr + 4), v0 = *(const f32x4*)vr, v1 = *(const f32x4*)(vr + 4);
+                float s = (k0.x * k0.x + k0.y * k0.y) + (k0.z * k0.z + k0.w * k0.w) + (k1.x * k1.x + k1.y * k1.y) + (k1.z * k1.z + k1.w * k1.w);
+                s += __shfl_xor(s, 1); s += __shfl_xor(s, 2); s += __shfl_xor(s, 4); s += __shfl_xor(s, 8);
+                const float rstd = rsqrtf(s * (1.f / 128.f) + EPS); const int c = (lane & 15) * 8;
+                float a[8] = {k0.x * rstd * gxk[c], k0.y * rstd * gxk[c + 1], k0.z * rstd * gxk[c + 2], k0.w * rstd * gxk[c + 3], k1.x * rstd * gxk[c + 4], k1.y * rstd * gxk[c + 5], k1.z * rstd * gxk[c + 6], k1.w * rstd * gxk[c + 7]};
+                float bb[8] = {v0.x, v0.y, v0.z, v0.w, v1.x, v1.y, v1.z, v1.w};
+                *(u32x4*)(XKB + (size_t)m * 512 + lane * 8) = pack8(a); *(u32x4*)(XVB + (size_t)m * 512 + lane * 8) = pack8(bb);
+            } }
+        {
+            LAS float* scr = (LAS float*)(LDSP + wave_ * 16896);
+            constexpr int TOT = (D / 64) * (2 * FF / 64) + (FF / 64) * (D / 64);
+            for (int it = gw; it < TOT; it += NGW) {
+                int r = it;
+                TRANSPOSE_JOB(1, P.in[I_F2GU], D, 2 * FF, WGU)
+                TRANSPOSE_JOB(0, P.in[I_F2DN], FF, D, WDN)
+            } }
+    }
+    SEAM(4);
+    if (IN(5)) {
+        { pg8::Gemm g = pg8::mk_gemm(CQ, WUQ, 1024, 1024, 1024); pg8::StaticOrder S; S.init(M / 256, QW / 256, (int)gridDim.x, (int)blockIdx.x);
+          pg8::EpiBf16S E{QB, QW, nullptr, nullptr}; pg8::gemm_phase(LDSP, g, S, E); }
+        { pg8::Gemm g = pg8::mk_gemm(CKV, WUKV, 512, 512, 512); pg8::StaticOrder S; S.init(M / 256, KVW / 256, (int)gridDim.x, (int)blockIdx.x);
+          pg8::EpiBf16S E{KVB, KVW, nullptr, nullptr}; pg8::gemm_phase(LDSP, g, S, E); }
+        { pg8::Gemm g = pg8::mk_gemm(PM, WPOOL, 2048, 2048, 512); g.ashift = 1; g.astride = 512; g.bmask = 1; g.bstride = 512;
+          pg8::StaticOrder S; S.init(M / 256, AW / 256, (int)gridDim.x, (int)blockIdx.x);
+          pg8::EpiBf16S E{AO, AW, P.in[I_PSCALE], nullptr}; pg8::gemm_phase(LDSP, g, S, E); }
     }
     SEAM(5);
     if (IN(6)) {
-        { pg8::Gemm g = pg8::mk_gemm(CQ, WUQ, 1024, 1024, 1024); pg8::StaticOrder S; S.init(M / 256, QW / 256, (int)gridDim.x, (int)blockIdx.x);
-          pg8::EpiBf16S E{QB, QW, nullptr}; pg8::gemm_phase(LDSP, g, S, E); }
-        { pg8::Gemm g = pg8::mk_gemm(CKV, WUKV, 512, 512, 512); pg8::StaticOrder S; S.init(M / 256, KVW / 256, (int)gridDim.x, (int)blockIdx.x);
-          pg8::EpiBf16S E{KVB, KVW, nullptr}; pg8::gemm_phase(LDSP, g, S, E); }
-        { pg8::Gemm g = pg8::mk_gemm(PM, WPOOL, 2048, 2048, 512); g.ashift = 1; g.astride = 512; g.bmask = 1; g.bstride = 512;
-          pg8::StaticOrder S; S.init(M / 256, AW / 256, (int)gridDim.x, (int)blockIdx.x);
-          pg8::EpiBf16S E{AO, AW, P.in[I_PSCALE]}; pg8::gemm_phase(LDSP, g, S, E); }
-    }
-    SEAM(6);
-    if (IN(7)) {
         PHASE_IDS();
         const float* gqn = P.in[I_QNN]; const float* gkn = P.in[I_KNN]; const float* gqr = P.in[I_QRN]; const int* pos = (const int*)P.in[I_POS];
         for (int m = gw; m < M; m += NGW) {
@@ -711,8 +750,11 @@
                 *(u32x4*)p = pack8(o); }
         }
     }
-    SEAM(7);
-    if (IN(8)) {
+    SEAM(6);
+#if RP_B > 1
+    for (int rep_ = 0; rep_ < RP_B; ++rep_) { if (rep_) GRID_BAR();
+#endif
+    if (IN(7)) {
         PHASE_IDS();
         const int r32 = lane & 31, hi5 = lane >> 5;
         for (int item = vcu_; item < 512; item += (int)gridDim.x) {
@@ -730,45 +772,32 @@
             }
         }
     }
+#if RP_B > 1
+    }
+#endif
+    SEAM(7);
+    if (IN(8)) {
+        pg8::Gemm g = pg8::mk_gemm(AO, WBP, AW, AW, AW); pg8::StaticOrder S; S.init(M / 256, D / 256, (int)gridDim.x, (int)blockIdx.x);
+        pg8::EpiMerge<false> E{MG, D, Z + Z_GP, ZW}; pg8::gemm_phase(LDSP, g, S, E);
+    }
     SEAM(8);
     if (IN(9)) {
-        pg8::Gemm g = pg8::mk_gemm(AO, WBP, AW, AW, AW); pg8::StaticOrder S; S.init(M / 256, D / 256, (int)gridDim.x, (int)blockIdx.x);
-        pg8::EpiMerge<false> E{MG, D, Z + Z_GP, ZW}; pg8::gemm_phase(LDSP, g, S, E);
+        pg8::Gemm g = pg8::mk_gemm(BO, WBM, AW, AW, AW); pg8::StaticOrder S; S.init(M / 256, D / 256, (int)gridDim.x, (int)blockIdx.x);
+        pg8::EpiMerge<true> E{MG, D, Z + Z_GM, ZW}; pg8::gemm_phase(LDSP, g, S, E);
     }
     SEAM(9);
     if (IN(10)) {
-        pg8::Gemm g = pg8::mk_gemm(BO, WBM, AW, AW, AW); pg8::StaticOrder S; S.init(M / 256, D / 256, (int)gridDim.x, (int)blockIdx.x);
-        pg8::EpiMerge<true> E{MG, D, Z + Z_GM, ZW}; pg8::gemm_phase(LDSP, g, S, E);
+        pg8::Gemm g = pg8::mk_gemm(MG, WOUT, D, D, D); pg8::StaticOrder S; S.init(M / 256, D / 256, (int)gridDim.x, (int)blockIdx.x);
+        pg8::EpiRes<true> E{OUT, OUT, D, 1.0f, UQ, P.in[I_XNORM], SS1}; pg8::gemm_phase(LDSP, g, S, E);
     }
     SEAM(10);
     if (IN(11)) {
-        pg8::Gemm g = pg8::mk_gemm(MG, WOUT, D, D, D); pg8::StaticOrder S; S.init(M / 256, D / 256, (int)gridDim.x, (int)blockIdx.x);
-        pg8::EpiResF32 E{OUT, OUT, D, 1.0f}; pg8::gemm_phase(LDSP, g, S, E);
+        pg8::Gemm g = pg8::mk_gemm(UQ, WXQ, D, D, 2048); g.ashift = 1; g.astride = 2048; g.bmask = 1; g.bstride = 2048;
+        pg8::StaticOrder S; S.init(M / 256, 4, (int)gridDim.x, (int)blockIdx.x);
+        pg8::EpiF32Split E{XQP, 512, 1, 1, (size_t)M * 512, SS1}; pg8::gemm_phase(LDSP, g, S, E);
     }
     SEAM(11);
     if (IN(12)) {
-        PHASE_IDS();
-        for (int m = gw; m < M; m += NGW) rms_row_4096(OUT + (size_t)m * D, P.in[I_XNORM], XN + (size_t)m * D, lane);
-        const float* gxk = P.in[I_XKN];
-        for (int m = gw; m < MMEM; m += NGW) {
-            const float* kr = XKV + (size_t)m * 1024 + lane * 8; const float* vr = kr + 512;
-            const f32x4 k0 = *(const f32x4*)kr, k1 = *(const f32x4*)(kr + 4), v0 = *(const f32x4*)vr, v1 = *(const f32x4*)(vr + 4);
-            float s = (k0.x * k0.x + k0.y * k0.y) + (k0.z * k0.z + k0.w * k0.w) + (k1.x * k1.x + k1.y * k1.y) + (k1.z * k1.z + k1.w * k1.w);
-            s += __shfl_xor(s, 1); s += __shfl_xor(s, 2); s += __shfl_xor(s, 4); s += __shfl_xor(s, 8);
-            const float rstd = rsqrtf(s * (1.f / 128.f) + EPS); const int c = (lane & 15) * 8;
-            float a[8] = {k0.x * rstd * gxk[c], k0.y * rstd * gxk[c + 1], k0.z * rstd * gxk[c + 2], k0.w * rstd * gxk[c + 3], k1.x * rstd * gxk[c + 4], k1.y * rstd * gxk[c + 5], k1.z * rstd * gxk[c + 6], k1.w * rstd * gxk[c + 7]};
-            float bb[8] = {v0.x, v0.y, v0.z, v0.w, v1.x, v1.y, v1.z, v1.w};
-            *(u32x4*)(XKB + (size_t)m * 512 + lane * 8) = pack8(a); *(u32x4*)(XVB + (size_t)m * 512 + lane * 8) = pack8(bb);
-        }
-    }
-    SEAM(12);
-    if (IN(13)) {
-        pg8::Gemm g = pg8::mk_gemm(XN, WXQ, D, D, 2048); g.ashift = 1; g.astride = 2048; g.bmask = 1; g.bstride = 2048;
-        pg8::StaticOrder S; S.init(M / 256, 4, (int)gridDim.x, (int)blockIdx.x);
-        pg8::EpiF32Split E{XQP, 512, 1, 1, (size_t)M * 512}; pg8::gemm_phase(LDSP, g, S, E);
-    }
-    SEAM(13);
-    if (IN(14)) {
         PHASE_IDS();
         const int r32 = lane & 31, hi5 = lane >> 5; const float* gxq = P.in[I_XQN];
         for (int item = vcu_; item < 256; item += (int)gridDim.x) {
@@ -790,25 +819,20 @@
                                        XO + row0 * 512 + h * 128, 512, 4, (char*)lds_raw);
         }
     }
+    SEAM(12);
+    if (IN(13)) {
+        pg8::Gemm g = pg8::mk_gemm(XO, WXO, 512, 512, 512); pg8::StaticOrder S; S.init(M / 256, D / 256, (int)gridDim.x, (int)blockIdx.x);
+        pg8::EpiRes<true> E{OUT, OUT, D, 1.0f, XN, P.in[I_F2N], SS2}; pg8::gemm_phase(LDSP, g, S, E);
+    }
+    SEAM(13);
+    if (IN(14)) {
+        pg8::Gemm g = pg8::mk_gemm(XN, WGU, D, D, D); pg8::StaticOrder S; S.init(M / 256, FF / 128, (int)gridDim.x, (int)blockIdx.x);
+        pg8::EpiSwiGLU E{HID, FF, SS2}; pg8::gemm_phase(LDSP, g, S, E);
+    }
     SEAM(14);
     if (IN(15)) {
-        pg8::Gemm g = pg8::mk_gemm(XO, WXO, 512, 512, 512); pg8::StaticOrder S; S.init(M / 256, D / 256, (int)gridDim.x, (int)blockIdx.x);
-        pg8::EpiResF32 E{OUT, OUT, D, 1.0f}; pg8::gemm_phase(LDSP, g, S, E);
-    }
-    SEAM(15);
-    if (IN(16)) {
-        PHASE_IDS();
-        for (int m = gw; m < M; m += NGW) rms_row_4096(OUT + (size_t)m * D, P.in[I_F2N], XN + (size_t)m * D, lane);
-    }
-    SEAM(16);
-    if (IN(17)) {
-        pg8::Gemm g = pg8::mk_gemm(XN, WGU, D, D, D); pg8::StaticOrder S; S.init(M / 256, FF / 128, (int)gridDim.x, (int)blockIdx.x);
-        pg8::EpiSwiGLU E{HID, FF}; pg8::gemm_phase(LDSP, g, S, E);
-    }
-    SEAM(17);
-    if (IN(18)) {
         pg8::Gemm g = pg8::mk_gemm(HID, WDN, FF, FF, FF); pg8::StaticOrder S; S.init(M / 256, D / 256, (int)gridDim.x, (int)blockIdx.x);
-        pg8::EpiResF32 E{OUT, OUT, D, 0.5f}; pg8::gemm_phase(LDSP, g, S, E);
+        pg8::EpiRes<false> E{OUT, OUT, D, 0.5f, nullptr, nullptr, nullptr}; pg8::gemm_phase(LDSP, g, S, E);
     }
 #undef IN
 #undef SEAM
```

Result: no change. 11.08 ms (-0.4%).
